# Kernel tuning notes

Hardware: AMD Instinct MI355X
Metric: run time of the kernel (lower is better)

## Reference

```python
"""One inference step (DEPTH trunk layers) of a hybrid autoregressive decoder shared by a prompt group and a sample group.

Layer (post-norm, DeepNorm residual scaling, macaron half-step FFNs):
  x <- LN1(ALPHA*x + 0.5*SwiGLU_1(x))
  x <- LN2(ALPHA*x + Mixer(x))
  x <- LN3(ALPHA*x + 0.5*SwiGLU_2(x))
Mixer: one combined input projection whose columns are split into
  [gMLP u | gMLP v | RG-LRU x-branch | RG-LRU gate branch | memory cross-attn query | 3 branch gates],
  three parallel branches (chunked causal spatial gating unit, Griffin recurrent block with conv4 + RG-LRU,
  4-head cross-attention into 256 memory tokens), each projected to D_MODEL, merged by per-channel sigmoid
  gates computed from the input, then one output projection.

Inputs: x_prompt (BATCH, SEQ, D_MODEL); x_sample (DEC_BATCH, DEC_SEQ, D_MODEL); mem_prompt (BATCH, N_MEM, D_MODEL);
  cache_mem_k, cache_mem_v (DEPTH, DEC_BATCH, N_MEM, XA_HEADS, XA_HEAD_DIM);
  state_conv (DEPTH, DEC_BATCH, CONV_W-1, BR_W); state_lru_h (DEPTH, DEC_BATCH, BR_W); weights with a leading DEPTH axis.
Returns the tuple
  (y_prompt (BATCH, SEQ, D_MODEL), y_sample (DEC_BATCH, DEC_SEQ, D_MODEL),
   new_mem_k_prompt (DEPTH, BATCH, N_MEM, XA_HEADS, XA_HEAD_DIM), new_mem_v_prompt (same),
   new_conv_prompt (DEPTH, BATCH, CONV_W-1, BR_W), new_lru_h_prompt (DEPTH, BATCH, BR_W),
   new_conv_sample (DEPTH, DEC_BATCH, CONV_W-1, BR_W), new_lru_h_sample (DEPTH, DEC_BATCH, BR_W),
   new_gmlp_v_sample (DEPTH, DEC_BATCH, DEC_SEQ, BR_W))
"""
import jax, jax.numpy as jnp
from jax import lax

D_MODEL = 2048
BATCH = 4
SEQ = 2048
DEPTH = 1
DEC_BATCH = 128
DEC_SEQ = 1

BR_W = D_MODEL // 2
N_BRANCH = 3
GMLP_GROUPS = 4
CHUNK = 128
LRU_BLOCKS = 8
LRU_BLOCK = BR_W // LRU_BLOCKS
CONV_W = 4
LRU_C = 8.0
N_MEM = 256
XA_HEADS = 4
XA_HEAD_DIM = BR_W // XA_HEADS
D_FF = 5632
IN_COLS = 5 * BR_W + N_BRANCH * D_MODEL
LN_EPS = 1e-5
ALPHA = (2.0 * DEPTH) ** 0.25
BETA = (8.0 * DEPTH) ** -0.25


def layer_norm(x, g, b):
    xf = x.astype(jnp.float32)
    mu = jnp.mean(xf, axis=-1, keepdims=True)
    var = jnp.mean(jnp.square(xf - mu), axis=-1, keepdims=True)
    return ((xf - mu) * lax.rsqrt(var + LN_EPS) * g.astype(jnp.float32) + b.astype(jnp.float32)).astype(x.dtype)


def swiglu_ffn(x, w_gu, w_down):
    g, u = jnp.split(x @ w_gu, 2, axis=-1)
    return (jax.nn.silu(g) * u) @ w_down


def chunk_spatial_gate(u, v, w_s, b_s):
    bsz, t, c = v.shape
    cl = min(t, CHUNK)
    pad = (-t) % cl
    vp = jnp.pad(v, ((0, 0), (0, pad), (0, 0)))
    nc = (t + pad) // cl
    vc = vp.reshape(bsz, nc, cl, GMLP_GROUPS, c // GMLP_GROUPS)
    mask = jnp.tril(jnp.ones((cl, cl), dtype=bool))
    w = jnp.where(mask, w_s[:, :cl, :cl], jnp.zeros((), w_s.dtype))
    s = jnp.einsum('gts,bnsgc->bntgc', w, vc) + b_s[:, :cl].T[None, None, :, :, None]
    s = s.reshape(bsz, nc * cl, c)[:, :t]
    return u * s


def causal_conv(x, buf, w, b):
    t = x.shape[1]
    xp = jnp.concatenate([buf.astype(x.dtype), x], axis=1)
    out = b
    for k in range(CONV_W):
        out = out + xp[:, k:k + t] * w[k]
    return out, xp[:, -(CONV_W - 1):]


def rg_lru(x, h0, w_a, b_a, w_x, b_x, lam):
    bsz, t, c = x.shape
    xb = x.reshape(bsz, t, LRU_BLOCKS, LRU_BLOCK)
    r = jax.nn.sigmoid((jnp.einsum('btki,kij->btkj', xb, w_a).reshape(bsz, t, c) + b_a).astype(jnp.float32))
    i = jax.nn.sigmoid((jnp.einsum('btki,kij->btkj', xb, w_x).reshape(bsz, t, c) + b_x).astype(jnp.float32))
    log_a = -LRU_C * r * jax.nn.softplus(-lam.astype(jnp.float32))
    a = jnp.exp(log_a)
    bterm = jnp.sqrt(-jnp.expm1(2.0 * log_a)) * (i * x.astype(jnp.float32))
    bterm = bterm.at[:, 0].add(a[:, 0] * h0.astype(jnp.float32))

    def combine(p, q):
        a1, b1 = p
        a2, b2 = q
        return a1 * a2, a2 * b1 + b2

    _, h = lax.associative_scan(combine, (a, bterm), axis=1)
    return h.astype(x.dtype), h[:, -1].astype(x.dtype)


def cross_attention(q, k, v):
    s = jnp.einsum('bthd,bmhd->bhtm', q, k).astype(jnp.float32) * (XA_HEAD_DIM ** -0.5)
    p = jax.nn.softmax(s, axis=-1).astype(v.dtype)
    return jnp.einsum('bhtm,bmhd->bthd', p, v)


def memory_kv(mem, g, b, w_kv):
    bsz = mem.shape[0]
    k, v = jnp.split(layer_norm(mem, g, b) @ w_kv, 2, axis=-1)
    return (k.reshape(bsz, N_MEM, XA_HEADS, XA_HEAD_DIM), v.reshape(bsz, N_MEM, XA_HEADS, XA_HEAD_DIM))


def token_mixer(x, mem_k, mem_v, conv_buf, h0, p):
    bsz, t, _ = x.shape
    z = x @ p['w_in']
    u, v, rx, rg, q, gl = jnp.split(z, [BR_W, 2 * BR_W, 3 * BR_W, 4 * BR_W, 5 * BR_W], axis=-1)
    u = jax.nn.gelu(u)
    v = layer_norm(jax.nn.gelu(v), p['gmlp_ln_g'], p['gmlp_ln_b'])
    y_gmlp = chunk_spatial_gate(u, v, p['gmlp_w_s'], p['gmlp_b_s'])
    xc, new_buf = causal_conv(rx, conv_buf, p['conv_w'], p['conv_b'])
    h, h_last = rg_lru(xc, h0, p['lru_w_a'], p['lru_b_a'], p['lru_w_x'], p['lru_b_x'], p['lru_lambda'])
    y_lru = jax.nn.gelu(rg) * h
    y_xa = cross_attention(q.reshape(bsz, t, XA_HEADS, XA_HEAD_DIM), mem_k, mem_v).reshape(bsz, t, BR_W)
    ys = jnp.stack([y_gmlp, y_lru, y_xa], axis=2)
    proj = jnp.einsum('btkc,kcd->btkd', ys, p['w_branch'])
    gates = jax.nn.sigmoid(gl.reshape(bsz, t, N_BRANCH, D_MODEL) + p['gate_b'])
    merged = jnp.einsum('btkd,btkd->btd', gates, proj)
    return merged @ p['w_out'], v, new_buf, h_last


def decoder_layer(x, mem_k, mem_v, conv_buf, h0, p):
    x = layer_norm(ALPHA * x + 0.5 * swiglu_ffn(x, p['ffn1_w_gu'], p['ffn1_w_down']), p['ln1_g'], p['ln1_b'])
    m, v_rows, new_buf, h_last = token_mixer(x, mem_k, mem_v, conv_buf, h0, p)
    x = layer_norm(ALPHA * x + m, p['ln2_g'], p['ln2_b'])
    x = layer_norm(ALPHA * x + 0.5 * swiglu_ffn(x, p['ffn2_w_gu'], p['ffn2_w_down']), p['ln3_g'], p['ln3_b'])
    return x, v_rows, new_buf, h_last


def _nrm(key, shape, scale):
    return scale * jax.random.normal(key, shape, jnp.float32)


def _gain(key, shape):
    return 1.0 + _nrm(key, shape, 0.02)


def setup_inputs(seed: int = 0) -> dict:
    key = jax.random.key(seed)
    ks = list(jax.random.split(key, 48))
    L, D = DEPTH, D_MODEL
    x_prompt = _nrm(ks[0], (BATCH, SEQ, D), 1.0)
    x_sample = _nrm(ks[1], (DEC_BATCH, DEC_SEQ, D), 1.0)
    mem_prompt = _nrm(ks[2], (BATCH, N_MEM, D), 1.0)
    cache_mem_k = _nrm(ks[3], (L, DEC_BATCH, N_MEM, XA_HEADS, XA_HEAD_DIM), 1.0)
    cache_mem_v = _nrm(ks[4], (L, DEC_BATCH, N_MEM, XA_HEADS, XA_HEAD_DIM), BETA)
    state_conv = _nrm(ks[5], (L, DEC_BATCH, CONV_W - 1, BR_W), 1.0)
    state_lru_h = _nrm(ks[6], (L, DEC_BATCH, BR_W), 0.5)
    ffn1_w_gu = _nrm(ks[7], (L, D, 2 * D_FF), BETA * D ** -0.5)
    ffn1_w_down = _nrm(ks[8], (L, D_FF, D), BETA * D_FF ** -0.5)
    ln1_g = _gain(ks[9], (L, D))
    ln1_b = _nrm(ks[10], (L, D), 0.02)
    w_in = _nrm(ks[11], (L, D, IN_COLS), D ** -0.5)
    gate_b = _nrm(ks[12], (L, N_BRANCH, D), 0.1)
    gmlp_ln_g = _gain(ks[13], (L, BR_W))
    gmlp_ln_b = _nrm(ks[14], (L, BR_W), 0.02)
    gmlp_w_s = _nrm(ks[15], (L, GMLP_GROUPS, CHUNK, CHUNK), CHUNK ** -0.5)
    gmlp_b_s = 1.0 + _nrm(ks[16], (L, GMLP_GROUPS, CHUNK), 0.1)
    conv_w = _nrm(ks[17], (L, CONV_W, BR_W), CONV_W ** -0.5)
    conv_b = _nrm(ks[18], (L, BR_W), 0.02)
    lru_w_a = _nrm(ks[19], (L, LRU_BLOCKS, LRU_BLOCK, LRU_BLOCK), LRU_BLOCK ** -0.5)
    lru_b_a = _nrm(ks[20], (L, BR_W), 0.02)
    lru_w_x = _nrm(ks[21], (L, LRU_BLOCKS, LRU_BLOCK, LRU_BLOCK), LRU_BLOCK ** -0.5)
    lru_b_x = _nrm(ks[22], (L, BR_W), 0.02)
    a_c = jax.random.uniform(ks[23], (L, BR_W), jnp.float32, 0.9, 0.999)
    a_base = a_c ** (1.0 / LRU_C)
    lru_lambda = jnp.log(a_base) - jnp.log1p(-a_base)
    mem_ln_g = _gain(ks[24], (L, D))
    mem_ln_b = _nrm(ks[25], (L, D), 0.02)
    w_mem_kv = jnp.concatenate([_nrm(ks[26], (L, D, BR_W), D ** -0.5),
                                _nrm(ks[27], (L, D, BR_W), BETA * D ** -0.5)], axis=-1)
    w_branch = _nrm(ks[28], (L, N_BRANCH, BR_W, D), BETA * BR_W ** -0.5)
    w_out = _nrm(ks[29], (L, D, D), BETA * D ** -0.5)
    ln2_g = _gain(ks[30], (L, D))
    ln2_b = _nrm(ks[31], (L, D), 0.02)
    ffn2_w_gu = _nrm(ks[32], (L, D, 2 * D_FF), BETA * D ** -0.5)
    ffn2_w_down = _nrm(ks[33], (L, D_FF, D), BETA * D_FF ** -0.5)
    ln3_g = _gain(ks[34], (L, D))
    ln3_b = _nrm(ks[35], (L, D), 0.02)
    return {'x_prompt': x_prompt, 'x_sample': x_sample, 'mem_prompt': mem_prompt,
            'cache_mem_k': cache_mem_k, 'cache_mem_v': cache_mem_v,
            'state_conv': state_conv, 'state_lru_h': state_lru_h,
            'ffn1_w_gu': ffn1_w_gu, 'ffn1_w_down': ffn1_w_down, 'ln1_g': ln1_g, 'ln1_b': ln1_b,
            'w_in': w_in, 'gate_b': gate_b, 'gmlp_ln_g': gmlp_ln_g, 'gmlp_ln_b': gmlp_ln_b,
            'gmlp_w_s': gmlp_w_s, 'gmlp_b_s': gmlp_b_s, 'conv_w': conv_w, 'conv_b': conv_b,
            'lru_w_a': lru_w_a, 'lru_b_a': lru_b_a, 'lru_w_x': lru_w_x, 'lru_b_x': lru_b_x,
            'lru_lambda': lru_lambda, 'mem_ln_g': mem_ln_g, 'mem_ln_b': mem_ln_b, 'w_mem_kv': w_mem_kv,
            'w_branch': w_branch, 'w_out': w_out, 'ln2_g': ln2_g, 'ln2_b': ln2_b,
            'ffn2_w_gu': ffn2_w_gu, 'ffn2_w_down': ffn2_w_down, 'ln3_g': ln3_g, 'ln3_b': ln3_b}


def reference(x_prompt, x_sample, mem_prompt, cache_mem_k, cache_mem_v, state_conv, state_lru_h,
              ffn1_w_gu, ffn1_w_down, ln1_g, ln1_b, w_in, gate_b, gmlp_ln_g, gmlp_ln_b, gmlp_w_s, gmlp_b_s,
              conv_w, conv_b, lru_w_a, lru_b_a, lru_w_x, lru_b_x, lru_lambda, mem_ln_g, mem_ln_b, w_mem_kv,
              w_branch, w_out, ln2_g, ln2_b, ffn2_w_gu, ffn2_w_down, ln3_g, ln3_b):
    xp, xs = x_prompt, x_sample
    bsz_p = x_prompt.shape[0]
    mk_p, mv_p, cb_p, hh_p, cb_s, hh_s, vr_s = [], [], [], [], [], [], []
    for l in range(DEPTH):
        p = {'ffn1_w_gu': ffn1_w_gu[l], 'ffn1_w_down': ffn1_w_down[l], 'ln1_g': ln1_g[l], 'ln1_b': ln1_b[l],
             'w_in': w_in[l], 'gate_b': gate_b[l], 'gmlp_ln_g': gmlp_ln_g[l], 'gmlp_ln_b': gmlp_ln_b[l],
             'gmlp_w_s': gmlp_w_s[l], 'gmlp_b_s': gmlp_b_s[l], 'conv_w': conv_w[l], 'conv_b': conv_b[l],
             'lru_w_a': lru_w_a[l], 'lru_b_a': lru_b_a[l], 'lru_w_x': lru_w_x[l], 'lru_b_x': lru_b_x[l],
             'lru_lambda': lru_lambda[l], 'w_branch': w_branch[l], 'w_out': w_out[l],
             'ln2_g': ln2_g[l], 'ln2_b': ln2_b[l], 'ffn2_w_gu': ffn2_w_gu[l], 'ffn2_w_down': ffn2_w_down[l],
             'ln3_g': ln3_g[l], 'ln3_b': ln3_b[l]}
        k_p, v_p = memory_kv(mem_prompt, mem_ln_g[l], mem_ln_b[l], w_mem_kv[l])
        zbuf = jnp.zeros((bsz_p, CONV_W - 1, BR_W), xp.dtype)
        zh = jnp.zeros((bsz_p, BR_W), xp.dtype)
        xp, _, nb_p, nh_p = decoder_layer(xp, k_p, v_p, zbuf, zh, p)
        xs, vrows_s, nb_s, nh_s = decoder_layer(xs, cache_mem_k[l], cache_mem_v[l], state_conv[l], state_lru_h[l], p)
        mk_p.append(k_p)
        mv_p.append(v_p)
        cb_p.append(nb_p)
        hh_p.append(nh_p)
        cb_s.append(nb_s)
        hh_s.append(nh_s)
        vr_s.append(vrows_s)
    return (xp, xs, jnp.stack(mk_p), jnp.stack(mv_p), jnp.stack(cb_p), jnp.stack(hh_p),
            jnp.stack(cb_s), jnp.stack(hh_s), jnp.stack(vr_s))
```

## Files before the change

### kernel.hip

```cpp
#include <hip/hip_runtime.h>
#include <hip/hip_cooperative_groups.h>
#include <cstdio>
#include <cstdint>
namespace cg = cooperative_groups;

#define LAS __attribute__((address_space(3)))
typedef unsigned short bf16_t;
typedef short bf16x8 __attribute__((ext_vector_type(8)));
typedef short bf16x4 __attribute__((ext_vector_type(4)));
typedef float f32x4 __attribute__((ext_vector_type(4)));
typedef float f32x2 __attribute__((ext_vector_type(2)));
typedef unsigned u32x4 __attribute__((ext_vector_type(4)));
typedef unsigned u32x2 __attribute__((ext_vector_type(2)));

constexpr int D = 2048, FF = 5632, BW = 1024, NZ = 11264;
constexpr int MP = 8192, MS = 128, MR = MP + MS, MPAD = 8448;
constexpr int SEQ = 2048, NB = 4, NMEM = 256, NH = 4, HD = 256;
constexpr float LN_EPS = 1e-5f;
constexpr float ALPHA = 1.189207115002721f;
constexpr int NTHREADS = 512, NWAVES = 8;

constexpr int XCD_BAR_WORDS_ = 3456;
constexpr size_t al256(size_t x) { return (x + 255) & ~(size_t)255; }
constexpr size_t WS_WGU1 = 0;
constexpr size_t WS_WD1 = WS_WGU1 + al256((size_t)NZ * D * 2);
constexpr size_t WS_WIN = WS_WD1 + al256((size_t)D * FF * 2);
constexpr size_t WS_WKV = WS_WIN + al256((size_t)NZ * D * 2);
constexpr size_t WS_WBR = WS_WKV + al256((size_t)D * D * 2);
constexpr size_t WS_WOUT = WS_WBR + al256((size_t)3 * D * BW * 2);
constexpr size_t WS_WGU2 = WS_WOUT + al256((size_t)D * D * 2);
constexpr size_t WS_WD2 = WS_WGU2 + al256((size_t)NZ * D * 2);
constexpr size_t WS_WLRU = WS_WD2 + al256((size_t)D * FF * 2);
constexpr size_t WS_WSP = WS_WLRU + al256((size_t)8 * 256 * 128 * 2);
constexpr size_t WS_XB = WS_WSP + al256((size_t)4 * 128 * 128 * 2);
constexpr size_t WS_ZH = WS_XB + al256((size_t)MPAD * D * 2);
constexpr size_t WS_Y = WS_ZH + al256((size_t)MPAD * NZ * 2);
constexpr size_t WS_X1 = WS_Y + al256((size_t)MPAD * D * 4);
constexpr size_t WS_VP = WS_X1 + al256((size_t)MPAD * D * 4);
constexpr size_t WS_HL = WS_VP + al256((size_t)MPAD * BW * 2);
constexpr size_t WS_AC = WS_HL + al256((size_t)MP * BW * 4);
constexpr size_t WS_SUM = WS_AC + al256((size_t)MP * BW * 4);
constexpr size_t WS_YS = WS_SUM + al256((size_t)64 * 2 * BW * 4);
constexpr size_t WS_MEMLN = WS_YS + al256((size_t)MPAD * 3 * BW * 2);
constexpr size_t WS_KB = WS_MEMLN + al256((size_t)1024 * D * 2);
constexpr size_t WS_VT = WS_KB + al256((size_t)1024 * 1024 * 2);
constexpr size_t WS_BAR = WS_VT + al256((size_t)1024 * 1024 * 2);
constexpr size_t WS_END = WS_BAR + al256((size_t)XCD_BAR_WORDS_ * 4);

constexpr size_t O_Y = 0;
constexpr size_t O_MK = (size_t)MR * D;
constexpr size_t O_MV = O_MK + (size_t)1024 * 1024;
constexpr size_t O_CP = O_MV + (size_t)1024 * 1024;
constexpr size_t O_HP = O_CP + (size_t)4 * 3 * 1024;
constexpr size_t O_CS = O_HP + (size_t)4 * 1024;
constexpr size_t O_HS = O_CS + (size_t)128 * 3 * 1024;
constexpr size_t O_VS = O_HS + (size_t)128 * 1024;
constexpr size_t O_END = O_VS + (size_t)128 * 1024;

constexpr int LDS_BYTES = 159744;

struct Params { const float* in[35]; float* out; unsigned char* ws; };
enum { I_XP = 0, I_XS, I_MEM, I_CK, I_CV, I_SCONV, I_SLRU, I_GU1, I_DN1, I_LN1G, I_LN1B, I_WIN, I_GATEB, I_GLNG, I_GLNB, I_WS, I_BS, I_CONVW, I_CONVB,
       I_LWA, I_LBA, I_LWX, I_LBX, I_LAM, I_MLNG, I_MLNB, I_WKV, I_WBR, I_WOUT, I_LN2G, I_LN2B, I_GU2, I_DN2, I_LN3G, I_LN3B };

__device__ __forceinline__ unsigned cvt_pk_bf16(float lo, float hi) { unsigned r; asm volatile("v_cvt_pk_bf16_f32 %0, %1, %2" : "=v"(r) : "v"(lo), "v"(hi)); return r; }
__device__ __forceinline__ float bf2f(unsigned short b) { return __uint_as_float(((unsigned)b) << 16); }
__device__ __forceinline__ float bflo(unsigned w) { return __uint_as_float(w << 16); }
__device__ __forceinline__ float bfhi(unsigned w) { return __uint_as_float(w & 0xffff0000u); }
__device__ __forceinline__ float sigmoidf_(float x) { return __builtin_amdgcn_rcpf(1.0f + __expf(-x)); }
__device__ __forceinline__ float siluf_(float x) { return x * sigmoidf_(x); }
__device__ __forceinline__ float gelu_tanh(float x) { return x * sigmoidf_(1.5957691216057308f * (x + 0.044715f * x * x * x)); }
__device__ __forceinline__ float wave_sum(float v) {
#pragma unroll
    for (int o = 1; o < 64; o <<= 1) v += __shfl_xor(v, o);
    return v;
}
__device__ __forceinline__ float wave_max(float v) {
#pragma unroll
    for (int o = 1; o < 64; o <<= 1) v = fmaxf(v, __shfl_xor(v, o));
    return v;
}

namespace pg8 {
constexpr int BM = 256, BK = 64, HALF = 128, HTB = HALF * BK * 2, STAGE_BYTES = 8 * HTB, NXCD = 8, WGM = 8;
__host__ __device__ __forceinline__ int lds_byte(int r, int c) { const int st = (r >> 4) * 2 + (c >> 5), rr = r & 15, cc = c & 31, ob = rr * 64 + cc * 2; return st * 1024 + (ob ^ (((ob >> 9) & 1) << 5)); }
__host__ __device__ __forceinline__ void stage_rc(int b, int& R, int& C) { const int st = b / 1024, sb = b % 1024, swz = sb ^ (((sb >> 9) & 1) << 5); R = (st >> 1) * 16 + swz / 64; C = (st & 1) * 32 + (swz % 64) / 2; }
__host__ __device__ __forceinline__ int perm32(int rho) { const int n = rho >> 4, i = rho & 15; return 8 * (i >> 2) + 4 * n + (i & 3); }

struct Unit { const char* A; const char* B; int pm, pn, kind; };

__device__ __forceinline__ void tile_of(int wgid, int nM, int nN, int& pm, int& pn) {
    const int nwg = nM * nN;
    { const int q = nwg / NXCD, r = nwg % NXCD, xcd = wgid % NXCD, off = wgid / NXCD; wgid = (xcd < r ? xcd * (q + 1) : r * (q + 1) + (xcd - r) * q) + off; }
    const int nig = WGM * nN, gid = wgid / nig, fm = gid * WGM, gsz = (nM - fm) < WGM ? (nM - fm) : WGM;
    pm = fm + ((wgid % nig) % gsz); pn = (wgid % nig) / gsz;
}
struct PlainSched {
    const bf16_t* A; const bf16_t* Bt; int nM, nN, lda, ldb, G, c;
    __device__ __forceinline__ bool next(int i, Unit& u) const {
        const int L = i * G + c; if (L >= nM * nN) return false;
        tile_of(L, nM, nN, u.pm, u.pn); u.kind = 0;
        u.A = (const char*)(A + (size_t)u.pm * BM * lda); u.B = (const char*)(Bt + (size_t)u.pn * BM * ldb); return true;
    }
};
struct WinSched {
    const bf16_t* XB_; const bf16_t* WIN_; const bf16_t* MEMLN_; const bf16_t* WKV_; int G, c;
    __device__ __forceinline__ bool next(int i, Unit& u) const {
        const int L = i * G + c; constexpr int NZU = 33 * 44;
        if (L < NZU) { tile_of(L, 33, 44, u.pm, u.pn); u.kind = 0; u.A = (const char*)(XB_ + (size_t)u.pm * BM * D); u.B = (const char*)(WIN_ + (size_t)u.pn * BM * D); return true; }
        if (L < NZU + 32) { const int j = L - NZU; u.pm = j >> 3; u.pn = j & 7; u.kind = 1; u.A = (const char*)(MEMLN_ + (size_t)u.pm * BM * D); u.B = (const char*)(WKV_ + (size_t)u.pn * BM * D); return true; }
        if (L < NZU + 48) { const int j = L - NZU - 32; u.pm = j >> 2; u.pn = j & 3; u.kind = 2; u.A = (const char*)(WKV_ + (size_t)(1024 + u.pm * BM) * D); u.B = (const char*)(MEMLN_ + (size_t)u.pn * BM * D); return true; }
        return false;
    }
};
struct BranchSched {
    const bf16_t* YS_; const bf16_t* WBR_; int G, c;
    __device__ __forceinline__ bool next(int i, Unit& u) const {
        const int t = (i / 3) * G + c, k = i % 3; if (t >= 256) return false;
        tile_of(t, 32, 8, u.pm, u.pn); u.kind = k;
        u.A = (const char*)(YS_ + (size_t)u.pm * BM * (3 * BW) + k * BW); u.B = (const char*)(WBR_ + (size_t)k * D * BW + (size_t)u.pn * BM * BW); return true;
    }
};

template <class Sched, class Epi, bool ALIGN_EPI, bool SP2>
__device__ __forceinline__ void gemm_phase(LAS unsigned char* lds, const int K, const int lda, const int ldb, const Sched& S, const Epi& E) {
    int tid = threadIdx.x; asm volatile("" : "+v"(tid));
    const int wid = __builtin_amdgcn_readfirstlane(tid >> 6), lane = tid & 63, wr = wid >> 2, wc = wid & 3, fr = lane & 15, fq = lane >> 4;
    const int nt = K / BK;
    unsigned voffA[2], voffB[2];
#pragma unroll
    for (int i = 0; i < 2; ++i) { int R, C; stage_rc(tid * 16 + i * 8192, R, C); const int Rb = Epi::PERM ? ((R & ~31) + perm32(R & 31)) : R;
        voffA[i] = (unsigned)(R * lda + C) * 2u; voffB[i] = (unsigned)(Rb * ldb + C) * 2u; }
    const size_t kstep = (size_t)(BK * 2);
    const size_t hstepA = (size_t)HALF * lda * 2, hstepB = (size_t)HALF * ldb * 2;
    const unsigned ldsw = (unsigned)wid * 1024u;
    const int aoff = lds_byte(wr * 64 + fr, fq * 8), boff = lds_byte(wc * 32 + fr, fq * 8);
#define PG8_SA(b, h) (((b) * 2 + (h)) * HTB)
#define PG8_SB(b, h) ((4 + (b) * 2 + (h)) * HTB)
#define PG8_STAGE(bufoff, gbase, voff) do { _Pragma("unroll") for (int _i = 0; _i < 2; ++_i) \
        __builtin_amdgcn_global_load_lds((const unsigned*)((const char*)(gbase) + (voff)[_i]), (LAS unsigned*)(lds + (bufoff) + ldsw + _i * 8192), 16, 0, 0); } while (0)
#define PG8_LDA(dst, b, h) do { _Pragma("unroll") for (int m = 0; m < 4; ++m) _Pragma("unroll") for (int k = 0; k < 2; ++k) dst[m][k] = *(const LAS bf16x8*)(lds + PG8_SA(b, h) + aoff + m * 2048 + k * 1024); } while (0)
#define PG8_LDB(dst, b, h) do { _Pragma("unroll") for (int n = 0; n < 2; ++n) _Pragma("unroll") for (int k = 0; k < 2; ++k) dst[n][k] = *(const LAS bf16x8*)(lds + PG8_SB(b, h) + boff + n * 2048 + k * 1024); } while (0)
#define PG8_MMA(ai, bj, At, Bt) do { __builtin_amdgcn_s_setprio(1); _Pragma("unroll") for (int m = 0; m < 4; ++m) _Pragma("unroll") for (int n = 0; n < 2; ++n) _Pragma("unroll") for (int k = 0; k < 2; ++k) \
        acc[ai][bj][m][n] = __builtin_amdgcn_mfma_f32_16x16x32_bf16(Bt[n][k], At[m][k], acc[ai][bj][m][n], 0, 0, 0); __builtin_amdgcn_s_setprio(0); } while (0)
#define PG8_WAIT_V(n) asm volatile("s_waitcnt vmcnt(" #n ")" ::: "memory")
#define PG8_WAIT_L(n) asm volatile("s_waitcnt lgkmcnt(" #n ")" ::: "memory")
#define PG8_BAR __builtin_amdgcn_s_barrier()
#define PG8_SCHED __builtin_amdgcn_sched_barrier(0)
    Unit cur, nxt; int ui = 0;
    if (!S.next(0, cur)) return;
    f32x4 acc[2][2][4][2];
#pragma unroll
    for (int a = 0; a < 2; ++a)
#pragma unroll
        for (int b = 0; b < 2; ++b)
#pragma unroll
            for (int m = 0; m < 4; ++m)
#pragma unroll
                for (int n = 0; n < 2; ++n) acc[a][b][m][n] = (f32x4){0.f, 0.f, 0.f, 0.f};
    bf16x8 At[4][2], B0[2][2], B1[2][2];
    const char* cA = cur.A; const char* cB = cur.B;
    if constexpr (SP2) {
        PG8_STAGE(PG8_SB(0, 0), cB, voffB); PG8_STAGE(PG8_SB(0, 1), cB + hstepB, voffB); PG8_STAGE(PG8_SA(0, 0), cA, voffA); PG8_STAGE(PG8_SA(0, 1), cA + hstepA, voffA);
        if (wr == 1) PG8_BAR;
        PG8_WAIT_V(2); PG8_BAR;
        PG8_STAGE(PG8_SB(1, 0), cB + kstep, voffB); PG8_STAGE(PG8_SA(1, 0), cA + kstep, voffA); PG8_STAGE(PG8_SB(1, 1), cB + hstepB + kstep, voffB);
        PG8_WAIT_V(6); PG8_BAR;
    } else {
        PG8_STAGE(PG8_SB(0, 0), cB, voffB); PG8_STAGE(PG8_SA(0, 0), cA, voffA); PG8_STAGE(PG8_SB(0, 1), cB + hstepB, voffB); PG8_STAGE(PG8_SA(0, 1), cA + hstepA, voffA);
        if (wr == 1) PG8_BAR;
        PG8_WAIT_V(4); PG8_BAR;
        PG8_STAGE(PG8_SB(1, 0), cB + kstep, voffB); PG8_STAGE(PG8_SA(1, 0), cA + kstep, voffA); PG8_STAGE(PG8_SB(1, 1), cB + hstepB + kstep, voffB);
        PG8_WAIT_V(6); PG8_BAR;
    }
    for (;;) {
        const bool has_next = S.next(ui + 1, nxt);
        const char* nA = has_next ? nxt.A : cA; const char* nB = has_next ? nxt.B : cB;
        for (int t = 0; t < nt; t += 2) {
            const bool last = (t == nt - 2);
            const char* a1 = cA + (size_t)(t + 1) * kstep;
            const char* a2 = last ? nA : cA + (size_t)(t + 2) * kstep; const char* b2 = last ? nB : cB + (size_t)(t + 2) * kstep;
            const char* a3 = a2 + kstep; const char* b3 = b2 + kstep;
            if constexpr (SP2) {
            PG8_LDB(B0, 0, 0); PG8_LDB(B1, 0, 1); PG8_SCHED; PG8_LDA(At, 0, 0); PG8_STAGE(PG8_SA(1, 1), a1 + hstepA, voffA);
            PG8_WAIT_V(8); PG8_WAIT_L(0); PG8_BAR; PG8_MMA(0, 0, At, B0); PG8_MMA(0, 1, At, B1); PG8_BAR; PG8_SCHED;
            PG8_LDA(At, 0, 1); PG8_STAGE(PG8_SB(0, 0), b2, voffB); PG8_STAGE(PG8_SB(0, 1), b2 + hstepB, voffB); PG8_STAGE(PG8_SA(0, 0), a2, voffA);
            PG8_WAIT_V(8); PG8_WAIT_L(0); PG8_BAR; PG8_MMA(1, 0, At, B0); PG8_MMA(1, 1, At, B1); PG8_BAR; PG8_SCHED;
            PG8_LDB(B0, 1, 0); PG8_LDB(B1, 1, 1); PG8_SCHED; PG8_LDA(At, 1, 0); PG8_STAGE(PG8_SA(0, 1), a2 + hstepA, voffA);
            PG8_WAIT_V(8); PG8_WAIT_L(0); PG8_BAR; PG8_MMA(0, 0, At, B0); PG8_MMA(0, 1, At, B1); PG8_BAR; PG8_SCHED;
            PG8_LDA(At, 1, 1); PG8_STAGE(PG8_SB(1, 0), b3, voffB); PG8_STAGE(PG8_SB(1, 1), b3 + hstepB, voffB); PG8_STAGE(PG8_SA(1, 0), a3, voffA);
            PG8_WAIT_V(8); PG8_WAIT_L(0); PG8_BAR; PG8_MMA(1, 0, At, B0); PG8_MMA(1, 1, At, B1); PG8_BAR; PG8_SCHED;
            } else {
            PG8_LDB(B0, 0, 0); PG8_SCHED; PG8_LDA(At, 0, 0); PG8_STAGE(PG8_SA(1, 1), a1 + hstepA, voffA);
            PG8_WAIT_L(8); PG8_BAR; PG8_WAIT_L(0); PG8_MMA(0, 0, At, B0); PG8_BAR; PG8_SCHED;
            PG8_LDB(B1, 0, 1); PG8_STAGE(PG8_SB(0, 0), b2, voffB);
            PG8_BAR; PG8_WAIT_L(0); PG8_MMA(0, 1, At, B1); PG8_BAR;
            PG8_LDA(At, 0, 1); PG8_STAGE(PG8_SA(0, 0), a2, voffA);
            PG8_BAR; PG8_WAIT_L(0); PG8_MMA(1, 0, At, B0); PG8_BAR; PG8_SCHED;
            PG8_STAGE(PG8_SB(0, 1), b2 + hstepB, voffB);
            PG8_WAIT_V(6); PG8_BAR; PG8_MMA(1, 1, At, B1); PG8_BAR;
            PG8_LDB(B0, 1, 0); PG8_SCHED; PG8_LDA(At, 1, 0); PG8_STAGE(PG8_SA(0, 1), a2 + hstepA, voffA);
            PG8_WAIT_L(8); PG8_BAR; PG8_WAIT_L(0); PG8_MMA(0, 0, At, B0); PG8_BAR; PG8_SCHED;
            PG8_LDB(B1, 1, 1); PG8_STAGE(PG8_SB(1, 0), b3, voffB);
            PG8_BAR; PG8_WAIT_L(0); PG8_MMA(0, 1, At, B1); PG8_BAR;
            PG8_LDA(At, 1, 1); PG8_STAGE(PG8_SA(1, 0), a3, voffA);
            PG8_BAR; PG8_WAIT_L(0); PG8_MMA(1, 0, At, B0); PG8_BAR; PG8_SCHED;
            PG8_STAGE(PG8_SB(1, 1), b3 + hstepB, voffB);
            PG8_WAIT_V(6); PG8_BAR; PG8_MMA(1, 1, At, B1); PG8_BAR;
            }
        }
        if constexpr (ALIGN_EPI) { if (wr == 0) PG8_BAR; }
        E(acc, cur, wr, wc, fr, fq);
        if (!has_next) break;
        bool keep = false;
        if constexpr (Epi::CAN_KEEP) keep = (cur.kind < 2);
        if (!keep) {
#pragma unroll
        for (int a = 0; a < 2; ++a)
#pragma unroll
            for (int b = 0; b < 2; ++b)
#pragma unroll
                for (int m = 0; m < 4; ++m)
#pragma unroll
                    for (int n = 0; n < 2; ++n) acc[a][b][m][n] = (f32x4){0.f, 0.f, 0.f, 0.f};
        }
        cur = nxt; cA = nA; cB = nB; ++ui;
        if constexpr (ALIGN_EPI) { if (wr == 1) PG8_BAR; }
    }
    PG8_WAIT_V(0);
    if constexpr (!ALIGN_EPI) { if (wr == 0) PG8_BAR; }
    PG8_BAR;
#undef PG8_SA
#undef PG8_SB
#undef PG8_STAGE
#undef PG8_LDA
#undef PG8_LDB
#undef PG8_MMA
#undef PG8_WAIT_V
#undef PG8_WAIT_L
#undef PG8_BAR
#undef PG8_SCHED
}


struct EpiSwiglu {
    static constexpr bool PERM = true, CAN_KEEP = false;
    bf16_t* H; int ldh;
    __device__ __forceinline__ void operator()(const f32x4 (&acc)[2][2][4][2], const Unit& u, int wr, int wc, int fr, int fq) const {
        const int row0 = u.pm * BM + wr * 64 + fr, col0 = u.pn * HALF + wc * 32 + 8 * fq;
#pragma unroll
        for (int ai = 0; ai < 2; ++ai)
#pragma unroll
            for (int m = 0; m < 4; ++m) {
                bf16_t* rowp = H + (size_t)(row0 + ai * HALF + m * 16) * ldh + col0;
                f32x4 v0, v1;
#pragma unroll
                for (int j = 0; j < 4; ++j) { v0[j] = siluf_(acc[ai][0][m][0][j]) * acc[ai][1][m][0][j]; v1[j] = siluf_(acc[ai][0][m][1][j]) * acc[ai][1][m][1][j]; }
                u32x4 w; w.x = cvt_pk_bf16(v0[0], v0[1]); w.y = cvt_pk_bf16(v0[2], v0[3]); w.z = cvt_pk_bf16(v1[0], v1[1]); w.w = cvt_pk_bf16(v1[2], v1[3]);
                *(u32x4*)rowp = w;
            }
    }
};
struct EpiResid {
    static constexpr bool PERM = false, CAN_KEEP = false;
    float* Y; const float* res; float alpha, scale; bool stream;
    __device__ __forceinline__ void operator()(const f32x4 (&acc)[2][2][4][2], const Unit& u, int wr, int wc, int fr, int fq) const {
        const int row0 = u.pm * BM + wr * 64 + fr, col0 = u.pn * BM + wc * 32 + 4 * fq;
#pragma unroll
        for (int ai = 0; ai < 2; ++ai)
#pragma unroll
            for (int m2 = 0; m2 < 2; ++m2) {
                f32x4 xv[2][2][2];
#pragma unroll
                for (int mm = 0; mm < 2; ++mm)
#pragma unroll
                    for (int bj = 0; bj < 2; ++bj)
#pragma unroll
                        for (int n = 0; n < 2; ++n) { const f32x4* rp = (const f32x4*)(res + (size_t)(row0 + ai * HALF + (2 * m2 + mm) * 16) * D + col0 + bj * HALF + n * 16); xv[mm][bj][n] = stream ? __builtin_nontemporal_load(rp) : *rp; }
#pragma unroll
                for (int mm = 0; mm < 2; ++mm)
#pragma unroll
                    for (int bj = 0; bj < 2; ++bj)
#pragma unroll
                        for (int n = 0; n < 2; ++n) *(f32x4*)(Y + (size_t)(row0 + ai * HALF + (2 * m2 + mm) * 16) * D + col0 + bj * HALF + n * 16) = xv[mm][bj][n] * alpha + acc[ai][bj][2 * m2 + mm][n] * scale;
            }
    }
};
struct EpiWin {
    static constexpr bool PERM = true, CAN_KEEP = false;
    bf16_t* Z; const LAS float* gate_b; float* outK; float* outV; bf16_t* KB; bf16_t* VT;
    __device__ __forceinline__ void operator()(const f32x4 (&acc)[2][2][4][2], const Unit& u, int wr, int wc, int fr, int fq) const {
        const int row0 = u.pm * BM + wr * 64 + fr, col0 = u.pn * BM + wc * 32 + 8 * fq;
        if (u.kind == 0) {
            const int mode = (u.pn < 8) ? 1 : (u.pn < 12) ? 0 : (u.pn < 16) ? 1 : (u.pn < 20) ? 0 : 2;
            f32x4 gb[2][2];
#pragma unroll
            for (int bj = 0; bj < 2; ++bj)
#pragma unroll
                for (int n = 0; n < 2; ++n) gb[bj][n] = (mode == 2) ? *(const LAS f32x4*)(gate_b + (col0 - 5120) + bj * HALF + 4 * n) : (f32x4){0.f, 0.f, 0.f, 0.f};
#pragma unroll
            for (int ai = 0; ai < 2; ++ai)
#pragma unroll
                for (int m = 0; m < 4; ++m) {
                    bf16_t* rowp = Z + (size_t)(row0 + ai * HALF + m * 16) * NZ + col0;
#pragma unroll
                    for (int bj = 0; bj < 2; ++bj) {
                        f32x4 v0 = acc[ai][bj][m][0], v1 = acc[ai][bj][m][1];
                        if (mode == 1) {
#pragma unroll
                            for (int j = 0; j < 4; ++j) { v0[j] = gelu_tanh(v0[j]); v1[j] = gelu_tanh(v1[j]); }
                        } else if (mode == 2) {
#pragma unroll
                            for (int j = 0; j < 4; ++j) { v0[j] = sigmoidf_(v0[j] + gb[bj][0][j]); v1[j] = sigmoidf_(v1[j] + gb[bj][1][j]); }
                        }
                        u32x4 w; w.x = cvt_pk_bf16(v0[0], v0[1]); w.y = cvt_pk_bf16(v0[2], v0[3]); w.z = cvt_pk_bf16(v1[0], v1[1]); w.w = cvt_pk_bf16(v1[2], v1[3]);
                        *(u32x4*)(rowp + bj * HALF) = w;
                    }
                }
        } else if (u.kind == 1) {
            const bool isk = u.pn < 4; const int c0 = col0 - (isk ? 0 : 1024);
            float* ob = isk ? outK : outV;
#pragma unroll
            for (int ai = 0; ai < 2; ++ai)
#pragma unroll
                for (int m = 0; m < 4; ++m) {
                    const size_t off = (size_t)(row0 + ai * HALF + m * 16) * 1024 + c0;
#pragma unroll
                    for (int bj = 0; bj < 2; ++bj) {
                        const f32x4 v0 = acc[ai][bj][m][0], v1 = acc[ai][bj][m][1];
                        __builtin_nontemporal_store(v0, (f32x4*)(ob + off + bj * HALF)); __builtin_nontemporal_store(v1, (f32x4*)(ob + off + bj * HALF + 4));
                        if (isk) { u32x4 w; w.x = cvt_pk_bf16(v0[0], v0[1]); w.y = cvt_pk_bf16(v0[2], v0[3]); w.z = cvt_pk_bf16(v1[0], v1[1]); w.w = cvt_pk_bf16(v1[2], v1[3]); *(u32x4*)(KB + off + bj * HALF) = w; }
                    }
                }
        } else {
#pragma unroll
            for (int ai = 0; ai < 2; ++ai)
#pragma unroll
                for (int m = 0; m < 4; ++m) {
                    bf16_t* rowp = VT + (size_t)(row0 + ai * HALF + m * 16) * 1024 + col0;
#pragma unroll
                    for (int bj = 0; bj < 2; ++bj) {
                        const f32x4 v0 = acc[ai][bj][m][0], v1 = acc[ai][bj][m][1];
                        u32x4 w; w.x = cvt_pk_bf16(v0[0], v0[1]); w.y = cvt_pk_bf16(v0[2], v0[3]); w.z = cvt_pk_bf16(v1[0], v1[1]); w.w = cvt_pk_bf16(v1[2], v1[3]);
                        *(u32x4*)(rowp + bj * HALF) = w;
                    }
                }
        }
    }
};
struct EpiMerge {
    static constexpr bool PERM = true, CAN_KEEP = true;
    const bf16_t* Z; bf16_t* MB;
    __device__ __forceinline__ void operator()(f32x4 (&acc)[2][2][4][2], const Unit& u, int wr, int wc, int fr, int fq) const {
        const int row0 = u.pm * BM + wr * 64 + fr, col0 = u.pn * BM + wc * 32 + 8 * fq;
        const bool last = (u.kind == 2);
        const int koff = 5120 + u.kind * 2048, noff = last ? 0 : 2048;
#pragma unroll
        for (int ai = 0; ai < 2; ++ai)
#pragma unroll
            for (int m2 = 0; m2 < 2; ++m2) {
                u32x4 ga[2][2], gb[2][2];
#pragma unroll
                for (int mm = 0; mm < 2; ++mm)
#pragma unroll
                    for (int bj = 0; bj < 2; ++bj) {
                        const bf16_t* zp = Z + (size_t)(row0 + ai * HALF + (2 * m2 + mm) * 16) * NZ + koff + col0 + bj * HALF;
                        ga[mm][bj] = *(const u32x4*)zp;
                        gb[mm][bj] = *(const u32x4*)(zp + noff);
                    }
#pragma unroll
                for (int mm = 0; mm < 2; ++mm)
#pragma unroll
                    for (int bj = 0; bj < 2; ++bj) {
                        const int m = 2 * m2 + mm;
                        const u32x4 a4 = ga[mm][bj], b4 = gb[mm][bj];
                        f32x4 g0 = (f32x4){bflo(a4.x), bfhi(a4.x), bflo(a4.y), bfhi(a4.y)}, g1 = (f32x4){bflo(a4.z), bfhi(a4.z), bflo(a4.w), bfhi(a4.w)};
                        const f32x4 h0 = (f32x4){bflo(b4.x), bfhi(b4.x), bflo(b4.y), bfhi(b4.y)}, h1 = (f32x4){bflo(b4.z), bfhi(b4.z), bflo(b4.w), bfhi(b4.w)};
#pragma unroll
                        for (int j = 0; j < 4; ++j) {
                            g0[j] = fmaxf(g0[j], 1e-6f) * (last ? 1.0f : __builtin_amdgcn_rcpf(fmaxf(h0[j], 1e-6f)));
                            g1[j] = fmaxf(g1[j], 1e-6f) * (last ? 1.0f : __builtin_amdgcn_rcpf(fmaxf(h1[j], 1e-6f)));
                        }
                        acc[ai][bj][m][0] *= g0; acc[ai][bj][m][1] *= g1;
                        if (last) {
                            const f32x4 v0 = acc[ai][bj][m][0], v1 = acc[ai][bj][m][1];
                            u32x4 w; w.x = cvt_pk_bf16(v0[0], v0[1]); w.y = cvt_pk_bf16(v0[2], v0[3]); w.z = cvt_pk_bf16(v1[0], v1[1]); w.w = cvt_pk_bf16(v1[2], v1[3]);
                            *(u32x4*)(MB + (size_t)(row0 + ai * HALF + m * 16) * D + col0 + bj * HALF) = w;
                        }
                    }
            }
    }
};
}

#ifndef PHMASK
#define PHMASK 0xFFFFFFFFu
#endif
#ifndef GREP
#define GREP 1
#endif
#ifndef NREP
#define NREP 1
#endif
#define PHON(n) (((PHMASK) >> (n)) & 1u)
#define LDS_WAIT() asm volatile("s_waitcnt lgkmcnt(0)" ::: "memory")

__device__ __forceinline__ void transpose_item(const float* W, int N, bf16_t* WT, int ldk, int k0, int n0, int dst_row0, LAS float* scr, int lane) {
    f32x4 v[8];
    const int n4 = (lane & 7) * 4, kr = lane >> 3;
#pragma unroll
    for (int i = 0; i < 8; ++i) v[i] = __builtin_nontemporal_load((const f32x4*)(W + (size_t)(k0 + kr + 8 * i) * N + n0 + n4));
#pragma unroll
    for (int i = 0; i < 8; ++i) { LAS float* d = scr + (kr + 8 * i) * 33 + n4; d[0] = v[i][0]; d[1] = v[i][1]; d[2] = v[i][2]; d[3] = v[i][3]; }
    LDS_WAIT(); asm volatile("" ::: "memory");
    const int c = lane & 7;
#pragma unroll
    for (int j = 0; j < 4; ++j) { const int n = (lane >> 3) + 8 * j; const LAS float* s = scr + (8 * c) * 33 + n;
        u32x4 o; o.x = cvt_pk_bf16(s[0 * 33], s[1 * 33]); o.y = cvt_pk_bf16(s[2 * 33], s[3 * 33]); o.z = cvt_pk_bf16(s[4 * 33], s[5 * 33]); o.w = cvt_pk_bf16(s[6 * 33], s[7 * 33]);
        *(u32x4*)(WT + (size_t)(dst_row0 + n) * ldk + k0 + 8 * c) = o; }
    LDS_WAIT(); asm volatile("" ::: "memory");
}
__device__ __forceinline__ void ln_row(const float* yrow, const float* g, const float* b, float* of, bf16_t* ob, int lane) {
    f32x4 v[8]; float s = 0.f;
#pragma unroll
    for (int j = 0; j < 8; ++j) { v[j] = *(const f32x4*)(yrow + 4 * lane + 256 * j); s += (v[j][0] + v[j][1]) + (v[j][2] + v[j][3]); }
    const float mean = wave_sum(s) * (1.f / D); float s2 = 0.f;
#pragma unroll
    for (int j = 0; j < 8; ++j) { v[j] = v[j] - mean; s2 += (v[j][0] * v[j][0] + v[j][1] * v[j][1]) + (v[j][2] * v[j][2] + v[j][3] * v[j][3]); }
    const float rstd = 1.0f / sqrtf(wave_sum(s2) * (1.f / D) + LN_EPS);
#pragma unroll
    for (int j = 0; j < 8; ++j) {
        const f32x4 gg = *(const f32x4*)(g + 4 * lane + 256 * j), bb = *(const f32x4*)(b + 4 * lane + 256 * j);
        const f32x4 o = v[j] * rstd * gg + bb;
        if (of) __builtin_nontemporal_store(o, (f32x4*)(of + 4 * lane + 256 * j));
        if (ob) { u32x2 w; w.x = cvt_pk_bf16(o[0], o[1]); w.y = cvt_pk_bf16(o[2], o[3]); *(u32x2*)(ob + 4 * lane + 256 * j) = w; }
    }
}

#define XB_TMO      128
#define XB_XCNT(j)  (256  + 64 * (j))
#define XB_XSUB(j)  (1280 + 64 * (j))
#define XB_XGEN(j)  (2304 + 64 * (j))
#define XB_TOP      3328
#define XB_TOPGEN   3392
#define XCD_BAR_WORDS 3456
#define XB_SPIN_CAP (1u << 22)
__device__ __forceinline__ unsigned xb_ld(unsigned* p)              { return __hip_atomic_load(p, __ATOMIC_RELAXED, __HIP_MEMORY_SCOPE_AGENT); }
__device__ __forceinline__ unsigned xb_add(unsigned* p, unsigned v) { return __hip_atomic_fetch_add(p, v, __ATOMIC_RELAXED, __HIP_MEMORY_SCOPE_AGENT); }
__device__ __forceinline__ unsigned xb_xcc_id() { return (unsigned)__builtin_amdgcn_s_getreg((3 << 11) | 20) & 0xFu; }
#define XB_SPIN(cond, bar) do { unsigned _sp = 0; while (cond) { __builtin_amdgcn_s_sleep(1); \
    if ((++_sp & 255u) == 0u) { if (xb_ld(&(bar)[XB_TMO])) break; if (_sp > XB_SPIN_CAP) { atomicAdd(&(bar)[XB_TMO], 1u); break; } } } } while (0)
struct XcdBarrier { unsigned* bar; unsigned x; volatile LAS unsigned* st; };
__device__ __forceinline__ XcdBarrier xcd_barrier_post(unsigned* bar, volatile LAS unsigned* st) {
    XcdBarrier b; b.bar = bar; b.x = xb_xcc_id(); b.st = st;
    if (threadIdx.x == 0) (void)xb_add(&bar[XB_XCNT(b.x)], 1u);
    return b;
}
__device__ __forceinline__ void xcd_barrier_complete(unsigned* bar, unsigned x, unsigned& nloc, unsigned& nx) {
    const unsigned G = gridDim.x * gridDim.y * gridDim.z;
    unsigned sum, cnt, mine, sp = 0u;
    for (;;) {
        sum = 0u; cnt = 0u; mine = 0u;
#pragma unroll
        for (unsigned j = 0; j < 16; ++j) { const unsigned c = xb_ld(&bar[XB_XCNT(j)]); sum += c; cnt += (c > 0u) ? 1u : 0u; mine = (j == x) ? c : mine; }
        if (sum == G) break;
        __builtin_amdgcn_s_sleep(1);
        if ((++sp & 255u) == 0u) { if (xb_ld(&bar[XB_TMO])) break; if (sp > XB_SPIN_CAP) { atomicAdd(&bar[XB_TMO], 1u); break; } }
    }
    nloc = mine > 0u ? mine : 1u; nx = cnt > 0u ? cnt : 1u;
}
__device__ __forceinline__ void xcd_barrier(const XcdBarrier& b) {
    asm volatile("s_waitcnt vmcnt(0)" ::: "memory");
    __syncthreads();
    if (threadIdx.x == 0) {
        unsigned* bar = b.bar;
        __builtin_amdgcn_s_waitcnt(0);
        unsigned nloc = b.st[0], nx = b.st[1];
        if (nloc == 0u) { xcd_barrier_complete(bar, b.x, nloc, nx); b.st[0] = nloc; b.st[1] = nx; }
        const unsigned old = xb_add(&bar[XB_XSUB(b.x)], 1u);
        const unsigned gen = old / nloc;
        if (old + 1u == (gen + 1u) * nloc) {
            __builtin_amdgcn_fence(__ATOMIC_RELEASE, "agent");
            asm volatile("s_waitcnt vmcnt(0)" ::: "memory");
            const unsigned og = xb_add(&bar[XB_TOP], 1u);
            const unsigned tg = og / nx;
            if (og + 1u == (tg + 1u) * nx) xb_add(&bar[XB_TOPGEN], 1u);
            else XB_SPIN(xb_ld(&bar[XB_TOPGEN]) == tg, bar);
            __builtin_amdgcn_fence(__ATOMIC_ACQUIRE, "agent");
            xb_add(&bar[XB_XGEN(b.x)], 1u);
            asm volatile("s_waitcnt vmcnt(0)" ::: "memory");
        } else {
            XB_SPIN(xb_ld(&bar[XB_XGEN(b.x)]) == gen, bar);
            __builtin_amdgcn_fence(__ATOMIC_ACQUIRE, "agent");
            asm volatile("s_waitcnt vmcnt(0)" ::: "memory");
        }
    }
    __syncthreads();
}

template <int MODE>
__device__ __forceinline__ void skinny(LAS unsigned char* lds, int bid, int G, int wave, int lane, const bf16_t* A, int lda, const bf16_t* Bt, int ldb, int K,
                                       float* Ys, const float* res, float alpha, float scale, const bf16_t* Zs, bf16_t* MBs) {
    const int fr = lane & 15, fq = lane >> 4, tw = wave & 3, kh = wave >> 2;
    LAS f32x4* red = (LAS f32x4*)lds;
    for (int T0 = bid * 4; T0 < 1024; T0 += G * 4) {
        const int T = T0 + tw, rt = T >> 7, ct = T & 127;
        f32x4 tot = (f32x4){0.f, 0.f, 0.f, 0.f};
        if (MODE == 0) {
            const int kb = kh * (K / 2);
            const bf16_t* ap = A + (size_t)(rt * 16 + fr) * lda + kb + fq * 8;
            const bf16_t* bp = Bt + (size_t)(ct * 16 + fr) * ldb + kb + fq * 8;
#pragma unroll 16
            for (int ks = 0; ks < K / 64; ++ks) {
                const bf16x8 af = *(const bf16x8*)(ap + ks * 32), bfv = *(const bf16x8*)(bp + ks * 32);
                tot = __builtin_amdgcn_mfma_f32_16x16x32_bf16(bfv, af, tot, 0, 0, 0);
            }
        } else {
#pragma unroll
            for (int k = 0; k < 3; ++k) {
                const int kb = kh * (BW / 2);
                const bf16_t* ap = A + (size_t)(rt * 16 + fr) * lda + k * BW + kb + fq * 8;
                const bf16_t* bp = Bt + (size_t)k * D * BW + (size_t)(ct * 16 + fr) * ldb + kb + fq * 8;
                f32x4 acc = (f32x4){0.f, 0.f, 0.f, 0.f};
#pragma unroll 8
                for (int ks = 0; ks < BW / 64; ++ks) {
                    const bf16x8 af = *(const bf16x8*)(ap + ks * 32), bfv = *(const bf16x8*)(bp + ks * 32);
                    acc = __builtin_amdgcn_mfma_f32_16x16x32_bf16(bfv, af, acc, 0, 0, 0);
                }
                const u32x2 gw = *(const u32x2*)(Zs + (size_t)(rt * 16 + fr) * NZ + 5120 + k * 2048 + ct * 16 + 4 * fq);
                tot += acc * (f32x4){bflo(gw.x), bfhi(gw.x), bflo(gw.y), bfhi(gw.y)};
            }
        }
        if (kh == 1) red[tw * 64 + lane] = tot;
        __syncthreads();
        if (kh == 0) {
            tot += red[tw * 64 + lane];
            const size_t off = (size_t)(rt * 16 + fr) * D + ct * 16 + 4 * fq;
            if (MODE == 0) { const f32x4 xv = *(const f32x4*)(res + off); *(f32x4*)(Ys + off) = xv * alpha + tot * scale; }
            else { u32x2 w; w.x = cvt_pk_bf16(tot[0], tot[1]); w.y = cvt_pk_bf16(tot[2], tot[3]); *(u32x2*)(MBs + off) = w; }
        }
        __syncthreads();
    }
}

#define WGU1 ((bf16_t*)(P.ws + WS_WGU1))
#define WD1 ((bf16_t*)(P.ws + WS_WD1))
#define WIN ((bf16_t*)(P.ws + WS_WIN))
#define WKV ((bf16_t*)(P.ws + WS_WKV))
#define WBR ((bf16_t*)(P.ws + WS_WBR))
#define WOUT ((bf16_t*)(P.ws + WS_WOUT))
#define WGU2 ((bf16_t*)(P.ws + WS_WGU2))
#define WD2 ((bf16_t*)(P.ws + WS_WD2))
#define WLRU ((bf16_t*)(P.ws + WS_WLRU))
#define WSP ((bf16_t*)(P.ws + WS_WSP))
#define XB ((bf16_t*)(P.ws + WS_XB))
#define Z ((bf16_t*)(P.ws + WS_ZH))
#define H ((bf16_t*)(P.ws + WS_ZH))
#define Y ((float*)(P.ws + WS_Y))
#define X1 ((float*)(P.ws + WS_X1))
#define VP ((bf16_t*)(P.ws + WS_VP))
#define HL ((float*)(P.ws + WS_HL))
#define AC ((float*)(P.ws + WS_AC))
#define SUM ((float*)(P.ws + WS_SUM))
#define YS ((bf16_t*)(P.ws + WS_YS))
#define MEMLN ((bf16_t*)(P.ws + WS_MEMLN))
#define KB ((bf16_t*)(P.ws + WS_KB))
#define VT ((bf16_t*)(P.ws + WS_VT))
__device__ __forceinline__ void p5d_sample_attn(const Params& P, LAS unsigned char* lds, int bid, int G, int tid_in) {
    int tid = tid_in; asm volatile("" : "+v"(tid));
    const int lane = tid & 63, wave = __builtin_amdgcn_readfirstlane(tid >> 6);

        LAS float* sS = (LAS float*)(lds + 131072);
        LAS float* sO = (LAS float*)(lds + 131072 + 1024);
        const int vb = (G % 8 == 0) ? (bid & 7) * (G >> 3) + (bid >> 3) : bid;
        for (int it = vb; it < 512; it += G) {
            const int b = it >> 2, h = it & 3;
            const u32x2 qw = *(const u32x2*)(Z + (size_t)(MP + b) * NZ + 4096 + h * HD + 4 * lane);
            const f32x4 q = (f32x4){bflo(qw.x), bfhi(qw.x), bflo(qw.y), bfhi(qw.y)};
            const float* kbase = P.in[I_CK] + ((size_t)(b * NMEM + 32 * wave) * NH + h) * HD + 4 * lane;
            const float* vbase = P.in[I_CV] + ((size_t)(b * NMEM + 32 * wave) * NH + h) * HD + 4 * lane;
            float d[32];
#pragma unroll
            for (int mi = 0; mi < 32; ++mi) {
                const f32x4 kv = __builtin_nontemporal_load((const f32x4*)(kbase + (size_t)mi * (NH * HD)));
                d[mi] = (kv[0] * q[0] + kv[1] * q[1]) + (kv[2] * q[2] + kv[3] * q[3]);
                if (mi == 15) asm volatile("" ::: "memory");
            }
#pragma unroll
            for (int i = 0; i < 16; ++i) { const bool hi = (lane & 32) != 0; const float snd = hi ? d[i] : d[i + 16], kp = hi ? d[i + 16] : d[i]; d[i] = kp + __shfl_xor(snd, 32); }
#pragma unroll
            for (int i = 0; i < 8; ++i) { const bool hi = (lane & 16) != 0; const float snd = hi ? d[i] : d[i + 8], kp = hi ? d[i + 8] : d[i]; d[i] = kp + __shfl_xor(snd, 16); }
#pragma unroll
            for (int i = 0; i < 4; ++i) { const bool hi = (lane & 8) != 0; const float snd = hi ? d[i] : d[i + 4], kp = hi ? d[i + 4] : d[i]; d[i] = kp + __shfl_xor(snd, 8); }
#pragma unroll
            for (int i = 0; i < 2; ++i) { const bool hi = (lane & 4) != 0; const float snd = hi ? d[i] : d[i + 2], kp = hi ? d[i + 2] : d[i]; d[i] = kp + __shfl_xor(snd, 4); }
            { const bool hi = (lane & 2) != 0; const float snd = hi ? d[0] : d[1], kp = hi ? d[1] : d[0]; d[0] = kp + __shfl_xor(snd, 2); }
            d[0] += __shfl_xor(d[0], 1);
            if ((lane & 1) == 0) sS[32 * wave + (lane >> 1)] = d[0] * 0.0625f;
            f32x4 vv[16];
#pragma unroll
            for (int mi = 0; mi < 16; ++mi) vv[mi] = __builtin_nontemporal_load((const f32x4*)(vbase + (size_t)mi * (NH * HD)));
            __syncthreads();
            float mx = fmaxf(fmaxf(sS[lane], sS[lane + 64]), fmaxf(sS[lane + 128], sS[lane + 192]));
            mx = wave_max(mx);
            float sm = __expf(sS[lane] - mx) + __expf(sS[lane + 64] - mx) + __expf(sS[lane + 128] - mx) + __expf(sS[lane + 192] - mx);
            sm = wave_sum(sm);
            const float inv = 1.0f / sm;
            f32x4 o = (f32x4){0.f, 0.f, 0.f, 0.f};
            f32x4 vw[16];
#pragma unroll
            for (int mi = 0; mi < 16; ++mi) vw[mi] = __builtin_nontemporal_load((const f32x4*)(vbase + (size_t)(16 + mi) * (NH * HD)));
#pragma unroll
            for (int mi = 0; mi < 16; ++mi) { const float p = __expf(sS[32 * wave + mi] - mx) * inv; o += vv[mi] * p; }
#pragma unroll
            for (int mi = 0; mi < 16; ++mi) { const float p = __expf(sS[32 * wave + 16 + mi] - mx) * inv; o += vw[mi] * p; }
            *(LAS f32x4*)(sO + wave * 256 + 4 * lane) = o;
            __syncthreads();
            if (tid < 256) {
                float a = 0.f;
#pragma unroll
                for (int w = 0; w < 8; ++w) a += sO[w * 256 + tid];
                YS[(size_t)(MP + b) * 3072 + 2048 + h * HD + tid] = (bf16_t)(cvt_pk_bf16(a, 0.f) & 0xffffu);
            }
            __syncthreads();
        }
}

__global__ void __launch_bounds__(NTHREADS, 2) fwd_kernel(Params P) {
    extern __shared__ __attribute__((aligned(16))) unsigned char lds_raw[];
    LAS unsigned char* lds = (LAS unsigned char*)lds_raw;
    cg::grid_group grid = cg::this_grid();
    const int tid = threadIdx.x, lane = tid & 63, wave = __builtin_amdgcn_readfirstlane(tid >> 6);
    const int G = gridDim.x, bid = blockIdx.x;
    const int gw = bid * NWAVES + wave, NGW = G * NWAVES;
    float* out = P.out;
    volatile LAS unsigned* bst = (volatile LAS unsigned*)(lds + LDS_BYTES - 64);
    if (tid == 0) { bst[0] = 0u; bst[1] = 0u; }
    __syncthreads();
    const XcdBarrier gbar = xcd_barrier_post((unsigned*)(P.ws + WS_BAR), bst);
#define GRID_BAR() xcd_barrier(gbar)

    if (PHON(0)) {
        LAS float* scr = (LAS float*)(lds + wave * 16384);
        constexpr int IT_GU = (D / 64) * (NZ / 32), IT_DN = (FF / 64) * (D / 32), IT_SQ = (D / 64) * (D / 32), IT_BR = (BW / 64) * (D / 32), IT_LR = 2 * 4;
        constexpr int IT_TOTAL = 3 * IT_GU + 2 * IT_DN + 2 * IT_SQ + 3 * IT_BR + 16 * IT_LR;
        for (int it = gw; it < IT_TOTAL; it += NGW) {
            int r = it; const float* W; bf16_t* WT; int N, ldk, mode = 0;
            if (r < IT_GU) { W = P.in[I_WIN]; WT = WIN; N = NZ; ldk = D; }
            else if ((r -= IT_GU) < IT_SQ) { W = P.in[I_WKV]; WT = WKV; N = D; ldk = D; }
            else if ((r -= IT_SQ) < 3 * IT_BR) { const int k = r / IT_BR; r -= k * IT_BR; W = P.in[I_WBR] + (size_t)k * BW * D; WT = WBR + (size_t)k * D * BW; N = D; ldk = BW; }
            else if ((r -= 3 * IT_BR) < IT_SQ) { W = P.in[I_WOUT]; WT = WOUT; N = D; ldk = D; }
            else if ((r -= IT_SQ) < IT_GU) { W = P.in[I_GU2]; WT = WGU2; N = NZ; ldk = D; mode = 1; }
            else if ((r -= IT_GU) < IT_DN) { W = P.in[I_DN2]; WT = WD2; N = D; ldk = FF; }
            else if ((r -= IT_DN) < 16 * IT_LR) { const int m = r / IT_LR; r -= m * IT_LR; const int k = m >> 1, x = m & 1;
                W = (x ? P.in[I_LWX] : P.in[I_LWA]) + (size_t)k * 128 * 128; WT = WLRU + (size_t)k * 256 * 128 + x * 128 * 128; N = 128; ldk = 128; }
            else if ((r -= 16 * IT_LR) < IT_DN) { W = P.in[I_DN1]; WT = WD1; N = D; ldk = FF; }
            else { r -= IT_DN; W = P.in[I_GU1]; WT = WGU1; N = NZ; ldk = D; mode = 1; }
            const int nblk = N / 32, kb = r / nblk, nb = r % nblk, n0 = 32 * nb;
            int dr = n0;
            if (mode == 1) dr = (n0 < FF) ? (n0 / 128) * 256 + (n0 % 128) : ((n0 - FF) / 128) * 256 + 128 + ((n0 - FF) % 128);
            transpose_item(W, N, WT, ldk, 64 * kb, n0, dr, scr, lane);
        }
        for (int i = gw * 64 + lane; i < 4 * 128 * 128; i += NGW * 64) { const int t = (i >> 7) & 127, s = i & 127; const float w = P.in[I_WS][i]; WSP[i] = (bf16_t)(cvt_pk_bf16(s <= t ? w : 0.f, 0.f) & 0xffffu); }
        for (size_t i = (size_t)gw * 64 + lane; i < (size_t)MPAD * D / 8; i += (size_t)NGW * 64) {
            const size_t e = i * 8; const int r = (int)(e / D);
            u32x4 w = (u32x4){0u, 0u, 0u, 0u};
            if (r < MR) { const float* src = (r < MP) ? P.in[I_XP] + e : P.in[I_XS] + (e - (size_t)MP * D);
                const f32x4 a = __builtin_nontemporal_load((const f32x4*)src), b = __builtin_nontemporal_load((const f32x4*)(src + 4));
                w.x = cvt_pk_bf16(a[0], a[1]); w.y = cvt_pk_bf16(a[2], a[3]); w.z = cvt_pk_bf16(b[0], b[1]); w.w = cvt_pk_bf16(b[2], b[3]); }
            *(u32x4*)(XB + e) = w;
        }
        for (int r = gw; r < 1024; r += NGW) ln_row(P.in[I_MEM] + (size_t)r * D, P.in[I_MLNG], P.in[I_MLNB], nullptr, MEMLN + (size_t)r * D, lane);
    }
    if (P.ws == nullptr) grid.sync();
    GRID_BAR();

    if (PHON(1)) {
        pg8::PlainSched S{XB, WGU1, 33, 44, D, D, G, bid};
        pg8::EpiSwiglu E{H, FF};
        pg8::gemm_phase<pg8::PlainSched, pg8::EpiSwiglu, true, true>(lds, D, D, D, S, E);
    }
    GRID_BAR();
    if (PHON(2)) {
        skinny<0>(lds, bid, G, wave, lane, H + (size_t)MP * FF, FF, WD1, FF, FF, Y + (size_t)MP * D, P.in[I_XS], ALPHA, 0.5f, nullptr, nullptr);
        pg8::PlainSched S{H, WD1, 32, 8, FF, FF, G, bid};
        pg8::EpiResid E{Y, P.in[I_XP], ALPHA, 0.5f, true};
        pg8::gemm_phase<pg8::PlainSched, pg8::EpiResid, true, true>(lds, FF, FF, FF, S, E);
    }
    GRID_BAR();
    if (PHON(3)) for (int r = gw; r < MR; r += NGW) ln_row(Y + (size_t)r * D, P.in[I_LN1G], P.in[I_LN1B], X1 + (size_t)r * D, XB + (size_t)r * D, lane);
    GRID_BAR();

    if (PHON(4)) {
        LAS float* gbl = (LAS float*)(lds + 131072);
        for (int i = tid; i < 3 * D / 4; i += NTHREADS) *(LAS f32x4*)(gbl + 4 * i) = *(const f32x4*)(P.in[I_GATEB] + 4 * i);
        __syncthreads();
        pg8::WinSched S{XB, WIN, MEMLN, WKV, G, bid};
        pg8::EpiWin E{Z, gbl, out + O_MK, out + O_MV, KB, VT};
        pg8::gemm_phase<pg8::WinSched, pg8::EpiWin, true, true>(lds, D, D, D, S, E);
    }
    GRID_BAR();

    const bool dfirst_ = ((bid >> 5) & 1) != 0;
    if (dfirst_ && PHON(8)) p5d_sample_attn(P, lds, bid, G, tid);
    if (PHON(5)) for (int r = gw; r < MR; r += NGW) {
        const bf16_t* zr = Z + (size_t)r * NZ + 1024;
        float v[16]; float s = 0.f;
#pragma unroll
        for (int h = 0; h < 2; ++h) { const u32x4 w = *(const u32x4*)(zr + 8 * lane + 512 * h);
            v[8 * h + 0] = bflo(w.x); v[8 * h + 1] = bfhi(w.x); v[8 * h + 2] = bflo(w.y); v[8 * h + 3] = bfhi(w.y); v[8 * h + 4] = bflo(w.z); v[8 * h + 5] = bfhi(w.z); v[8 * h + 6] = bflo(w.w); v[8 * h + 7] = bfhi(w.w); }
#pragma unroll
        for (int j = 0; j < 16; ++j) s += v[j];
        const float mean = wave_sum(s) * (1.f / BW); float s2 = 0.f;
#pragma unroll
        for (int j = 0; j < 16; ++j) { v[j] -= mean; s2 += v[j] * v[j]; }
        const float rstd = 1.0f / sqrtf(wave_sum(s2) * (1.f / BW) + LN_EPS);
#pragma unroll
        for (int h = 0; h < 2; ++h) {
            const int c0 = 8 * lane + 512 * h; float o[8];
#pragma unroll
            for (int j = 0; j < 8; ++j) o[j] = v[8 * h + j] * rstd * P.in[I_GLNG][c0 + j] + P.in[I_GLNB][c0 + j];
            u32x4 w; w.x = cvt_pk_bf16(o[0], o[1]); w.y = cvt_pk_bf16(o[2], o[3]); w.z = cvt_pk_bf16(o[4], o[5]); w.w = cvt_pk_bf16(o[6], o[7]);
            *(u32x4*)(VP + (size_t)r * BW + c0) = w;
            if (r >= MP) { float* ov = out + O_VS + (size_t)(r - MP) * BW + c0; *(f32x4*)ov = (f32x4){o[0], o[1], o[2], o[3]}; *(f32x4*)(ov + 4) = (f32x4){o[4], o[5], o[6], o[7]}; }
        }
    }
    if (PHON(6)) {
        LAS bf16_t* XCB = (LAS bf16_t*)lds;
        LAS float* AARR = (LAS float*)lds;
        LAS float* XCF = (LAS float*)(lds + 65536);
        for (int it = bid; it < 65 * 8; it += G) {
            const int c = it >> 3, k = it & 7; const bool smp = (c == 64);
            const int r0 = c * 128, ch0 = k * 128;
            int lane_o = lane; asm volatile("" : "+v"(lane_o));
            const int fr = lane_o & 15, fq = lane_o >> 4, rh = wave >> 2, cq = wave & 3;
            bf16x8 wfr[4][4];
            {
                const bf16_t* wb = WLRU + (size_t)k * 256 * 128;
#pragma unroll
                for (int ct = 0; ct < 4; ++ct)
#pragma unroll
                    for (int ks = 0; ks < 4; ++ks) wfr[ct][ks] = *(const bf16x8*)(wb + (size_t)((ct >> 1) * 128 + 32 * cq + 16 * (ct & 1) + fr) * 128 + ks * 32 + fq * 8);
            }
            LAS float* prm = (LAS float*)(lds + 131072 + 4096);
            if (tid < 128) { prm[tid] = P.in[I_LBA][ch0 + tid]; prm[128 + tid] = P.in[I_LBX][ch0 + tid]; prm[256 + tid] = __logf(1.0f + __expf(-P.in[I_LAM][ch0 + tid])); }
            {
                const int c4 = (tid & 31) * 4, rg = tid >> 5;
                const int ch = ch0 + c4;
                const f32x4 w0 = *(const f32x4*)(P.in[I_CONVW] + 0 * BW + ch), w1 = *(const f32x4*)(P.in[I_CONVW] + 1 * BW + ch), w2 = *(const f32x4*)(P.in[I_CONVW] + 2 * BW + ch), w3 = *(const f32x4*)(P.in[I_CONVW] + 3 * BW + ch);
                const f32x4 cb = *(const f32x4*)(P.in[I_CONVB] + ch);
                if (!smp) {
                    const bool first = ((c & 15) == 0);
                    const int rs = rg * 8;
                    const bool hist = !(first && rs == 0);
                    u32x2 zr[11];
#pragma unroll
                    for (int i = 0; i < 11; ++i) { zr[i] = (u32x2){0u, 0u}; if (i >= 3 || hist) zr[i] = *(const u32x2*)(Z + (size_t)(r0 + rs - 3 + i) * NZ + 2048 + ch); }
#define ZF(i) ((f32x4){bflo(zr[i].x), bfhi(zr[i].x), bflo(zr[i].y), bfhi(zr[i].y)})
#pragma unroll
                    for (int i = 0; i < 8; ++i) {
                        const int row = rs + i;
                        const f32x4 x0 = ZF(i + 3);
                        const f32x4 xc = cb + w3 * x0 + w2 * ZF(i + 2) + w1 * ZF(i + 1) + w0 * ZF(i);
                        *(LAS f32x4*)(XCF + row * 128 + c4) = xc;
                        u32x2 w; w.x = cvt_pk_bf16(xc[0], xc[1]); w.y = cvt_pk_bf16(xc[2], xc[3]);
                        *(LAS u32x2*)(XCB + row * 136 + c4) = w;
                        if ((c & 15) == 15 && row >= 125) *(f32x4*)(out + O_CP + (size_t)((c >> 4) * 3 + (row - 125)) * BW + ch) = x0;
                    }
#undef ZF
                } else {
#pragma unroll 4
                    for (int i = 0; i < 8; ++i) {
                        const int row = rg * 8 + i;
                        const float* sc = P.in[I_SCONV] + (size_t)row * 3 * BW + ch;
                        const f32x4 b0 = *(const f32x4*)sc, b1 = *(const f32x4*)(sc + BW), b2 = *(const f32x4*)(sc + 2 * BW);
                        const u32x2 a = *(const u32x2*)(Z + (size_t)(MP + row) * NZ + 2048 + ch);
                        const f32x4 x0 = (f32x4){bflo(a.x), bfhi(a.x), bflo(a.y), bfhi(a.y)};
                        const f32x4 xc = cb + w3 * x0 + w2 * b2 + w1 * b1 + w0 * b0;
                        *(LAS f32x4*)(XCF + row * 128 + c4) = xc;
                        u32x2 w; w.x = cvt_pk_bf16(xc[0], xc[1]); w.y = cvt_pk_bf16(xc[2], xc[3]);
                        *(LAS u32x2*)(XCB + row * 136 + c4) = w;
                        float* oc = out + O_CS + (size_t)row * 3 * BW + ch;
                        *(f32x4*)oc = b1; *(f32x4*)(oc + BW) = b2; *(f32x4*)(oc + 2 * BW) = x0;
                    }
                }
            }
            __syncthreads();
            f32x4 ga[4][4];
#pragma unroll
            for (int rt = 0; rt < 4; ++rt)
#pragma unroll
                for (int ct = 0; ct < 4; ++ct) ga[rt][ct] = (f32x4){0.f, 0.f, 0.f, 0.f};
#pragma unroll
            for (int rt = 0; rt < 4; ++rt) {
                bf16x8 af[4];
#pragma unroll
                for (int ks = 0; ks < 4; ++ks) af[ks] = *(const LAS bf16x8*)(XCB + (64 * rh + 16 * rt + fr) * 136 + ks * 32 + fq * 8);
#pragma unroll
                for (int ct = 0; ct < 4; ++ct)
#pragma unroll
                    for (int ks = 0; ks < 4; ++ks) ga[rt][ct] = __builtin_amdgcn_mfma_f32_16x16x32_bf16(af[ks], wfr[ct][ks], ga[rt][ct], 0, 0, 0);
            }
            __syncthreads();
#pragma unroll
            for (int cl = 0; cl < 2; ++cl) {
                const int chl = 32 * cq + 16 * cl + fr, chg = ch0 + chl;
                const float ba = prm[chl], bx = prm[128 + chl], sp = prm[256 + chl];
#pragma unroll
                for (int rt = 0; rt < 4; ++rt)
#pragma unroll
                    for (int j = 0; j < 4; ++j) {
                        const int row = 64 * rh + 16 * rt + 4 * fq + j;
                        const float rr = sigmoidf_(ga[rt][cl][j] + ba), ii = sigmoidf_(ga[rt][2 + cl][j] + bx);
                        const float la = -8.0f * rr * sp;
                        const float a = __expf(la);
                        const float xc = XCF[row * 128 + chl];
                        const float bt = __builtin_amdgcn_sqrtf(fmaxf(1.0f - a * a, 0.f)) * (ii * xc);
                        if (smp) {
                            const float h = a * P.in[I_SLRU][(size_t)row * BW + chg] + bt;
                            out[O_HS + (size_t)row * BW + chg] = h;
                            const float rgv = bf2f(Z[(size_t)(MP + row) * NZ + 3072 + chg]);
                            YS[(size_t)(MP + row) * 3072 + 1024 + chg] = (bf16_t)(cvt_pk_bf16(rgv * h, 0.f) & 0xffffu);
                        } else {
                            AARR[row * 128 + chl] = a; XCF[row * 128 + chl] = bt;
                        }
                        if (j == 3) asm volatile("" ::: "memory");
                    }
            }
            __syncthreads();
            if (!smp) {
                {
                    LAS float* segA = (LAS float*)(lds + 131072); LAS float* segH = segA + 512;
                    const int seg = tid >> 7, chn = tid & 127;
                    float h = 0.f, pa = 1.f;
#pragma unroll 8
                    for (int i = 0; i < 32; ++i) { const int o = (32 * seg + i) * 128 + chn; const float a = AARR[o], b = XCF[o]; h = a * h + b; pa *= a; XCF[o] = h; AARR[o] = pa; }
                    segA[tid] = pa; segH[tid] = h;
                    __syncthreads();
                    float cA = 1.f, cH = 0.f;
                    for (int sg = 0; sg < seg; ++sg) { const float sa = segA[sg * 128 + chn]; cH = sa * cH + segH[sg * 128 + chn]; cA *= sa; }
                    if (seg > 0) {
#pragma unroll 8
                        for (int i = 0; i < 32; ++i) { const int o = (32 * seg + i) * 128 + chn; const float hl = XCF[o], pc = AARR[o]; XCF[o] = hl + pc * cH; AARR[o] = pc * cA; }
                    }
                    if (seg == 3) { SUM[(size_t)(c * 2 + 0) * BW + ch0 + chn] = pa * cA; SUM[(size_t)(c * 2 + 1) * BW + ch0 + chn] = h + pa * cH; }
                }
                __syncthreads();
#pragma unroll
                for (int i = 0; i < 8; ++i) { const int e = (i * 512 + tid) * 4, row = e >> 7, cc = e & 127;
                    *(f32x4*)(HL + (size_t)(r0 + row) * BW + ch0 + cc) = *(const LAS f32x4*)(XCF + e);
                    *(f32x4*)(AC + (size_t)(r0 + row) * BW + ch0 + cc) = *(const LAS f32x4*)(AARR + e); }
            }
            __syncthreads();
        }
    }
    if (PHON(7)) for (int it = bid; it < 256; it += G) {
        const int b = it >> 6, h = (it >> 4) & 3, qt = it & 15;
        int lane_o = lane; asm volatile("" : "+v"(lane_o));
        const int fr = lane_o & 15, fq = lane_o >> 4;
        const int row0 = b * SEQ + qt * 128 + wave * 16;
        bf16x8 qf[8];
#pragma unroll
        for (int ks = 0; ks < 8; ++ks) qf[ks] = *(const bf16x8*)(Z + (size_t)(row0 + fr) * NZ + 4096 + h * HD + ks * 32 + fq * 8);
        f32x4 s[16];
        LAS bf16_t* KL = (LAS bf16_t*)lds;
        __syncthreads();
        {
            const bf16_t* kb = KB + (size_t)(b * NMEM) * 1024 + h * HD;
            u32x4 t[16];
#pragma unroll
            for (int i = 0; i < 16; ++i) { const int e = tid + i * NTHREADS, m = e >> 5, c8 = (e & 31) * 8; t[i] = *(const u32x4*)(kb + (size_t)m * 1024 + c8); }
#pragma unroll
            for (int i = 0; i < 16; ++i) { const int e = tid + i * NTHREADS, m = e >> 5, c8 = (e & 31) * 8; *(LAS u32x4*)(KL + m * 264 + c8) = t[i]; }
        }
        asm volatile("" ::: "memory");
        u32x4 tv[16];
        {
            const bf16_t* vt0 = VT + (size_t)(h * HD) * 1024 + b * NMEM;
#pragma unroll
            for (int i = 0; i < 16; ++i) { const int e = tid + i * NTHREADS, dd = e >> 5, c8 = (e & 31) * 8; tv[i] = *(const u32x4*)(vt0 + (size_t)dd * 1024 + c8); }
        }
        __syncthreads();
#pragma unroll
        for (int mt = 0; mt < 16; ++mt) {
            s[mt] = (f32x4){0.f, 0.f, 0.f, 0.f};
#pragma unroll
            for (int ks = 0; ks < 8; ++ks) {
                const bf16x8 kf = *(const LAS bf16x8*)(KL + (mt * 16 + fr) * 264 + ks * 32 + fq * 8);
                s[mt] = __builtin_amdgcn_mfma_f32_16x16x32_bf16(kf, qf[ks], s[mt], 0, 0, 0);
            }
        }
        __syncthreads();
#pragma unroll
        for (int i = 0; i < 16; ++i) { const int e = tid + i * NTHREADS, dd = e >> 5, c8 = (e & 31) * 8; *(LAS u32x4*)(KL + dd * 264 + c8) = tv[i]; }
        float mx = -3.0e38f;
#pragma unroll
        for (int mt = 0; mt < 16; ++mt) mx = fmaxf(mx, fmaxf(fmaxf(s[mt][0], s[mt][1]), fmaxf(s[mt][2], s[mt][3])));
        mx = fmaxf(mx, __shfl_xor(mx, 16)); mx = fmaxf(mx, __shfl_xor(mx, 32));
        float sm = 0.f;
#pragma unroll
        for (int mt = 0; mt < 16; ++mt)
#pragma unroll
            for (int j = 0; j < 4; ++j) { const float p = __expf((s[mt][j] - mx) * 0.0625f); s[mt][j] = p; sm += p; }
        sm += __shfl_xor(sm, 16); sm += __shfl_xor(sm, 32);
        const float inv = 1.0f / sm;
        bf16x8 pf[8];
#pragma unroll
        for (int ks = 0; ks < 8; ++ks) {
            u32x4 w; w.x = cvt_pk_bf16(s[2 * ks][0], s[2 * ks][1]); w.y = cvt_pk_bf16(s[2 * ks][2], s[2 * ks][3]); w.z = cvt_pk_bf16(s[2 * ks + 1][0], s[2 * ks + 1][1]); w.w = cvt_pk_bf16(s[2 * ks + 1][2], s[2 * ks + 1][3]);
            pf[ks] = __builtin_bit_cast(bf16x8, w);
        }
        __syncthreads();
#pragma unroll 4
        for (int dt = 0; dt < 16; ++dt) {
            f32x4 o = (f32x4){0.f, 0.f, 0.f, 0.f};
#pragma unroll
            for (int ks = 0; ks < 8; ++ks) {
                const LAS bf16_t* vp = KL + (dt * 16 + fr) * 264 + ks * 32 + 4 * fq;
                const u32x2 lo = *(const LAS u32x2*)vp, hi = *(const LAS u32x2*)(vp + 16);
                const u32x4 w = (u32x4){lo.x, lo.y, hi.x, hi.y};
                o = __builtin_amdgcn_mfma_f32_16x16x32_bf16(__builtin_bit_cast(bf16x8, w), pf[ks], o, 0, 0, 0);
            }
            u32x2 w; w.x = cvt_pk_bf16(o[0] * inv, o[1] * inv); w.y = cvt_pk_bf16(o[2] * inv, o[3] * inv);
            *(u32x2*)(YS + (size_t)(row0 + fr) * 3072 + 2048 + h * HD + dt * 16 + 4 * fq) = w;
        }
    }
    if (!dfirst_ && PHON(8)) p5d_sample_attn(P, lds, bid, G, tid);
    GRID_BAR();

    if (PHON(9)) for (int it = bid; it < 256; it += G) {
        const int c = it >> 2, rq = it & 3, n = c & 15, cb = c & ~15;
        const int ch = 2 * tid;
        f32x2 carry = (f32x2){0.f, 0.f};
        {
            f32x2 pa[15], hh[15];
#pragma unroll
            for (int j = 0; j < 15; ++j) { pa[j] = (f32x2){1.f, 1.f}; hh[j] = (f32x2){0.f, 0.f};
                if (j < n) { pa[j] = *(const f32x2*)(SUM + (size_t)((cb + j) * 2 + 0) * BW + ch); hh[j] = *(const f32x2*)(SUM + (size_t)((cb + j) * 2 + 1) * BW + ch); } }
#pragma unroll
            for (int j = 0; j < 15; ++j) carry = pa[j] * carry + hh[j];
        }
#pragma unroll 8
        for (int i = 0; i < 32; ++i) {
            const int r = c * 128 + rq * 32 + i;
            const f32x2 hl = __builtin_nontemporal_load((const f32x2*)(HL + (size_t)r * BW + ch)), ac = __builtin_nontemporal_load((const f32x2*)(AC + (size_t)r * BW + ch));
            const f32x2 hv = hl + ac * carry;
            const unsigned rw = *(const unsigned*)(Z + (size_t)r * NZ + 3072 + ch);
            *(unsigned*)(YS + (size_t)r * 3072 + 1024 + ch) = cvt_pk_bf16(bflo(rw) * hv[0], bfhi(rw) * hv[1]);
            if (n == 15 && rq == 3 && i == 31) *(f32x2*)(out + O_HP + (size_t)(c >> 4) * BW + ch) = hv;
        }
    }
    if (PHON(10)) {
        LAS bf16_t* VL = (LAS bf16_t*)lds;
        for (int e = bid * NTHREADS + tid; e < MS * BW / 2; e += G * NTHREADS) {
            const int r = e / (BW / 2), c2 = (e % (BW / 2)) * 2, g = c2 >> 8;
            const float w00 = P.in[I_WS][(size_t)g * 128 * 128], b0 = P.in[I_BS][g * 128];
            const unsigned vw = *(const unsigned*)(VP + (size_t)(MP + r) * BW + c2), uw = *(const unsigned*)(Z + (size_t)(MP + r) * NZ + c2);
            *(unsigned*)(YS + (size_t)(MP + r) * 3072 + c2) = cvt_pk_bf16(bflo(uw) * (w00 * bflo(vw) + b0), bfhi(uw) * (w00 * bfhi(vw) + b0));
        }
        for (int it = bid; it < 256; it += G) {
            const int g = it & 3, cn = it >> 2;
            const int r0 = cn * 128;
            __syncthreads();
            {
                u32x4 vt8[8];
#pragma unroll
                for (int i = 0; i < 8; ++i) { const int e = tid + i * NTHREADS, s = e >> 5, c8 = (e & 31) * 8; vt8[i] = *(const u32x4*)(VP + (size_t)(r0 + s) * BW + g * 256 + c8); }
#pragma unroll
                for (int i = 0; i < 8; ++i) { const int e = tid + i * NTHREADS, s = e >> 5, c8 = (e & 31) * 8; *(LAS u32x4*)(VL + s * 264 + c8) = vt8[i]; }
            }
            __syncthreads();
            const int fr = lane & 15, fq = lane >> 4;
            bf16x8 vf[2][4];
#pragma unroll
            for (int ct = 0; ct < 2; ++ct)
#pragma unroll
                for (int ks = 0; ks < 4; ++ks) {
                    bf16x8 t;
#pragma unroll
                    for (int j = 0; j < 8; ++j) t[j] = (short)VL[(ks * 32 + fq * 8 + j) * 264 + (2 * wave + ct) * 16 + fr];
                    vf[ct][ks] = t;
                }
            const bf16_t* wsp = WSP + (size_t)g * 128 * 128;
            u32x2 uwp[8][2];
#pragma unroll
            for (int tt = 0; tt < 8; ++tt)
#pragma unroll
                for (int ct = 0; ct < 2; ++ct) uwp[tt][ct] = *(const u32x2*)(Z + (size_t)(r0 + tt * 16 + fr) * NZ + g * 256 + (2 * wave + ct) * 16 + 4 * fq);
#pragma unroll
            for (int tt = 0; tt < 8; ++tt) {
                f32x4 o0 = (f32x4){0.f, 0.f, 0.f, 0.f}, o1 = o0;
#pragma unroll
                for (int ks = 0; ks < 4; ++ks) {
                    const bf16x8 wf = *(const bf16x8*)(wsp + (size_t)(tt * 16 + fr) * 128 + ks * 32 + fq * 8);
                    o0 = __builtin_amdgcn_mfma_f32_16x16x32_bf16(vf[0][ks], wf, o0, 0, 0, 0);
                    o1 = __builtin_amdgcn_mfma_f32_16x16x32_bf16(vf[1][ks], wf, o1, 0, 0, 0);
                }
                if ((tt & 3) == 3) asm volatile("" ::: "memory");
                const int t = tt * 16 + fr; const float bs = P.in[I_BS][g * 128 + t];
                const size_t r = (size_t)(r0 + t);
#pragma unroll
                for (int ct = 0; ct < 2; ++ct) {
                    const f32x4 o = ct ? o1 : o0;
                    const int cc = g * 256 + (2 * wave + ct) * 16 + 4 * fq;
                    const u32x2 uw = uwp[tt][ct];
                    u32x2 w; w.x = cvt_pk_bf16(bflo(uw.x) * (o[0] + bs), bfhi(uw.x) * (o[1] + bs)); w.y = cvt_pk_bf16(bflo(uw.y) * (o[2] + bs), bfhi(uw.y) * (o[3] + bs));
                    *(u32x2*)(YS + r * 3072 + cc) = w;
                }
            }
        }
        __syncthreads();
    }
    GRID_BAR();

    if (PHON(11)) {
        skinny<1>(lds, bid, G, wave, lane, YS + (size_t)MP * 3 * BW, 3 * BW, WBR, BW, BW, nullptr, nullptr, 0.f, 0.f, Z + (size_t)MP * NZ, XB + (size_t)MP * D);
        pg8::BranchSched S{YS, WBR, G, bid};
        pg8::EpiMerge E{Z, XB};
        pg8::gemm_phase<pg8::BranchSched, pg8::EpiMerge, true, true>(lds, BW, 3 * BW, BW, S, E);
    }
    GRID_BAR();
    if (PHON(12)) {
        skinny<0>(lds, bid, G, wave, lane, XB + (size_t)MP * D, D, WOUT, D, D, Y + (size_t)MP * D, X1 + (size_t)MP * D, ALPHA, 1.0f, nullptr, nullptr);
        pg8::PlainSched S{XB, WOUT, 32, 8, D, D, G, bid};
        pg8::EpiResid E{Y, X1, ALPHA, 1.0f, false};
        pg8::gemm_phase<pg8::PlainSched, pg8::EpiResid, true, true>(lds, D, D, D, S, E);
    }
    GRID_BAR();
    if (PHON(13)) for (int r = gw; r < MR; r += NGW) ln_row(Y + (size_t)r * D, P.in[I_LN2G], P.in[I_LN2B], X1 + (size_t)r * D, XB + (size_t)r * D, lane);
    GRID_BAR();
    if (PHON(14)) {
        pg8::PlainSched S{XB, WGU2, 33, 44, D, D, G, bid};
        pg8::EpiSwiglu E{H, FF};
        pg8::gemm_phase<pg8::PlainSched, pg8::EpiSwiglu, true, true>(lds, D, D, D, S, E);
    }
    GRID_BAR();
    if (PHON(15)) {
        skinny<0>(lds, bid, G, wave, lane, H + (size_t)MP * FF, FF, WD2, FF, FF, Y + (size_t)MP * D, X1 + (size_t)MP * D, ALPHA, 0.5f, nullptr, nullptr);
        pg8::PlainSched S{H, WD2, 32, 8, FF, FF, G, bid};
        pg8::EpiResid E{Y, X1, ALPHA, 0.5f, false};
        pg8::gemm_phase<pg8::PlainSched, pg8::EpiResid, true, true>(lds, FF, FF, FF, S, E);
    }
    GRID_BAR();
    if (PHON(16)) for (int r = gw; r < MR; r += NGW) ln_row(Y + (size_t)r * D, P.in[I_LN3G], P.in[I_LN3B], out + O_Y + (size_t)r * D, nullptr, lane);
}

extern "C" void kernel_launch(void* const* d_in, const int* in_sizes, int n_in, void* d_out, int out_size, void* d_ws, size_t ws_size, hipStream_t stream) {
    static int grid = 0;
    if (grid == 0) {
        if (n_in != 35 || (size_t)out_size != O_END || ws_size < WS_END) { fprintf(stderr, "kernel_launch: unexpected shapes: n_in %d out %d (want %zu) ws %zu (need %zu)\n", n_in, out_size, (size_t)O_END, ws_size, (size_t)WS_END); grid = -1; return; }
        int dev = 0, cus = 0, per_cu = 0;
        hipGetDevice(&dev);
        hipDeviceGetAttribute(&cus, hipDeviceAttributeMultiprocessorCount, dev);
        hipFuncSetAttribute((const void*)fwd_kernel, hipFuncAttributeMaxDynamicSharedMemorySize, LDS_BYTES);
        hipOccupancyMaxActiveBlocksPerMultiprocessor(&per_cu, (const void*)fwd_kernel, NTHREADS, LDS_BYTES);
        if (per_cu < 1) { fprintf(stderr, "kernel_launch: occupancy query says %d blocks/CU\n", per_cu); per_cu = 1; }
        (void)hipGetLastError();
        grid = cus;
    }
    if (grid < 0) return;
    Params p{};
    for (int i = 0; i < 35; ++i) p.in[i] = (const float*)d_in[i];
    p.out = (float*)d_out; p.ws = (unsigned char*)d_ws;
    (void)hipMemsetAsync((char*)d_ws + WS_BAR, 0, (size_t)XCD_BAR_WORDS_ * 4, stream);
    void* args[] = {&p};
    hipError_t e = hipLaunchCooperativeKernel((const void*)fwd_kernel, dim3(grid), dim3(NTHREADS), args, LDS_BYTES, stream);
    if (e != hipSuccess) fprintf(stderr, "cooperative launch failed: %s (grid %d)\n", hipGetErrorString(e), grid);
}
```

Baseline: 1.948 ms.

## Fold LayerNorms into GEMM epilogues via row stats and gamma-folded weights

Removes the standalone LN1 and LN2 row passes and their two grid barriers. Residual epilogues now write fp32 and bf16 pre-norm outputs and atomically accumulate per-row sum and sum-of-squares. LN gamma is folded into the input-projection and FFN2 weights during transposition, together with per-column weight sums and beta terms. The following GEMM epilogues apply the mean/rstd correction, and the residual path normalizes on the fly. The cost is extra atomics, a wider workspace memset, and a single-pass variance whose cancellation and bf16 rounding of the pre-norm activations may reduce accuracy.

After: 1.940 ms. No clear change (-0.4%).

```diff
diff --git a/kernel.hip b/kernel.hip
--- a/kernel.hip
+++ b/kernel.hip
@@ -45,7 +45,9 @@
 constexpr size_t WS_KB = WS_MEMLN + al256((size_t)1024 * D * 2);
 constexpr size_t WS_VT = WS_KB + al256((size_t)1024 * 1024 * 2);
 constexpr size_t WS_BAR = WS_VT + al256((size_t)1024 * 1024 * 2);
-constexpr size_t WS_END = WS_BAR + al256((size_t)XCD_BAR_WORDS_ * 4);
+constexpr size_t WS_CS = WS_BAR + al256((size_t)XCD_BAR_WORDS_ * 4);
+constexpr size_t WS_RS = WS_CS + al256((size_t)2 * 2 * NZ * 4);
+constexpr size_t WS_END = WS_RS + al256((size_t)2 * MPAD * 2 * 4);
 
 constexpr size_t O_Y = 0;
 constexpr size_t O_MK = (size_t)MR * D;
@@ -70,6 +72,7 @@
 __device__ __forceinline__ float sigmoidf_(float x) { return __builtin_amdgcn_rcpf(1.0f + __expf(-x)); }
 __device__ __forceinline__ float siluf_(float x) { return x * sigmoidf_(x); }
 __device__ __forceinline__ float gelu_tanh(float x) { return x * sigmoidf_(1.5957691216057308f * (x + 0.044715f * x * x * x)); }
+__device__ __forceinline__ f32x2 ln_stats(f32x2 sm) { const float mu = sm[0] * (1.f / D); const float var = fmaxf(sm[1] * (1.f / D) - mu * mu, 0.f); return (f32x2){mu, 1.0f / sqrtf(var + LN_EPS)}; }
 __device__ __forceinline__ float wave_sum(float v) {
 #pragma unroll
     for (int o = 1; o < 64; o <<= 1) v += __shfl_xor(v, o);
@@ -246,16 +249,30 @@
 struct EpiSwiglu {
     static constexpr bool PERM = true, CAN_KEEP = false;
     bf16_t* H; int ldh;
+    const float* rsum; const float* cs;
     __device__ __forceinline__ void operator()(const f32x4 (&acc)[2][2][4][2], const Unit& u, int wr, int wc, int fr, int fq) const {
         const int row0 = u.pm * BM + wr * 64 + fr, col0 = u.pn * HALF + wc * 32 + 8 * fq;
+        f32x4 s1[2][2], s2[2][2];
+#pragma unroll
+        for (int bj = 0; bj < 2; ++bj)
+#pragma unroll
+            for (int n = 0; n < 2; ++n) { s1[bj][n] = (f32x4){0.f, 0.f, 0.f, 0.f}; s2[bj][n] = s1[bj][n];
+                if (rsum) { const int ci = u.pn * BM + bj * HALF + wc * 32 + 8 * fq + 4 * n; s1[bj][n] = *(const f32x4*)(cs + ci); s2[bj][n] = *(const f32x4*)(cs + NZ + ci); } }
 #pragma unroll
         for (int ai = 0; ai < 2; ++ai)
 #pragma unroll
             for (int m = 0; m < 4; ++m) {
-                bf16_t* rowp = H + (size_t)(row0 + ai * HALF + m * 16) * ldh + col0;
+                const int r = row0 + ai * HALF + m * 16;
+                bf16_t* rowp = H + (size_t)r * ldh + col0;
+                f32x2 st = (f32x2){0.f, 1.f};
+                if (rsum) st = ln_stats(*(const f32x2*)(rsum + 2 * (size_t)r));
                 f32x4 v0, v1;
 #pragma unroll
-                for (int j = 0; j < 4; ++j) { v0[j] = siluf_(acc[ai][0][m][0][j]) * acc[ai][1][m][0][j]; v1[j] = siluf_(acc[ai][0][m][1][j]) * acc[ai][1][m][1][j]; }
+                for (int j = 0; j < 4; ++j) {
+                    const float g0 = st[1] * (acc[ai][0][m][0][j] - st[0] * s1[0][0][j]) + s2[0][0][j], u0 = st[1] * (acc[ai][1][m][0][j] - st[0] * s1[1][0][j]) + s2[1][0][j];
+                    const float g1 = st[1] * (acc[ai][0][m][1][j] - st[0] * s1[0][1][j]) + s2[0][1][j], u1 = st[1] * (acc[ai][1][m][1][j] - st[0] * s1[1][1][j]) + s2[1][1][j];
+                    v0[j] = siluf_(g0) * u0; v1[j] = siluf_(g1) * u1;
+                }
                 u32x4 w; w.x = cvt_pk_bf16(v0[0], v0[1]); w.y = cvt_pk_bf16(v0[2], v0[3]); w.z = cvt_pk_bf16(v1[0], v1[1]); w.w = cvt_pk_bf16(v1[2], v1[3]);
                 *(u32x4*)rowp = w;
             }
@@ -263,32 +280,56 @@
 };
 struct EpiResid {
     static constexpr bool PERM = false, CAN_KEEP = false;
-    float* Y; const float* res; float alpha, scale; bool stream;
+    float* Y; const float* res; const float* rin; const float* lg; const float* lb; float alpha, scale; bf16_t* yb; float* rout; bool stream;
     __device__ __forceinline__ void operator()(const f32x4 (&acc)[2][2][4][2], const Unit& u, int wr, int wc, int fr, int fq) const {
         const int row0 = u.pm * BM + wr * 64 + fr, col0 = u.pn * BM + wc * 32 + 4 * fq;
+        f32x4 gg[2][2], bb[2][2];
+#pragma unroll
+        for (int bj = 0; bj < 2; ++bj)
+#pragma unroll
+            for (int n = 0; n < 2; ++n) { gg[bj][n] = (f32x4){1.f, 1.f, 1.f, 1.f}; bb[bj][n] = (f32x4){0.f, 0.f, 0.f, 0.f};
+                if (rin) { gg[bj][n] = *(const f32x4*)(lg + col0 + bj * HALF + n * 16); bb[bj][n] = *(const f32x4*)(lb + col0 + bj * HALF + n * 16); } }
 #pragma unroll
         for (int ai = 0; ai < 2; ++ai)
 #pragma unroll
             for (int m2 = 0; m2 < 2; ++m2) {
-                f32x4 xv[2][2][2];
-#pragma unroll
-                for (int mm = 0; mm < 2; ++mm)
+                f32x4 xv[2][2][2]; f32x2 st[2];
+#pragma unroll
+                for (int mm = 0; mm < 2; ++mm) {
+                    const int r = row0 + ai * HALF + (2 * m2 + mm) * 16;
+                    st[mm] = (f32x2){0.f, 1.f};
+                    if (rin) st[mm] = ln_stats(*(const f32x2*)(rin + 2 * (size_t)r));
 #pragma unroll
                     for (int bj = 0; bj < 2; ++bj)
 #pragma unroll
-                        for (int n = 0; n < 2; ++n) { const f32x4* rp = (const f32x4*)(res + (size_t)(row0 + ai * HALF + (2 * m2 + mm) * 16) * D + col0 + bj * HALF + n * 16); xv[mm][bj][n] = stream ? __builtin_nontemporal_load(rp) : *rp; }
-#pragma unroll
-                for (int mm = 0; mm < 2; ++mm)
+                        for (int n = 0; n < 2; ++n) { const f32x4* rp = (const f32x4*)(res + (size_t)r * D + col0 + bj * HALF + n * 16); xv[mm][bj][n] = stream ? __builtin_nontemporal_load(rp) : *rp; }
+                }
+#pragma unroll
+                for (int mm = 0; mm < 2; ++mm) {
+                    const int r = row0 + ai * HALF + (2 * m2 + mm) * 16;
+                    float ps = 0.f, pq = 0.f;
 #pragma unroll
                     for (int bj = 0; bj < 2; ++bj)
 #pragma unroll
-                        for (int n = 0; n < 2; ++n) *(f32x4*)(Y + (size_t)(row0 + ai * HALF + (2 * m2 + mm) * 16) * D + col0 + bj * HALF + n * 16) = xv[mm][bj][n] * alpha + acc[ai][bj][2 * m2 + mm][n] * scale;
+                        for (int n = 0; n < 2; ++n) {
+                            const f32x4 x = (xv[mm][bj][n] - st[mm][0]) * (gg[bj][n] * st[mm][1]) + bb[bj][n];
+                            const f32x4 o = x * alpha + acc[ai][bj][2 * m2 + mm][n] * scale;
+                            const size_t off = (size_t)r * D + col0 + bj * HALF + n * 16;
+                            *(f32x4*)(Y + off) = o;
+                            if (yb) { u32x2 w; w.x = cvt_pk_bf16(o[0], o[1]); w.y = cvt_pk_bf16(o[2], o[3]); *(u32x2*)(yb + off) = w; }
+                            ps += (o[0] + o[1]) + (o[2] + o[3]); pq += (o[0] * o[0] + o[1] * o[1]) + (o[2] * o[2] + o[3] * o[3]);
+                        }
+                    if (rout) {
+                        ps += __shfl_xor(ps, 16); pq += __shfl_xor(pq, 16); ps += __shfl_xor(ps, 32); pq += __shfl_xor(pq, 32);
+                        if (fq == 0) { atomicAdd(rout + 2 * (size_t)r, ps); atomicAdd(rout + 2 * (size_t)r + 1, pq); }
+                    }
+                }
             }
     }
 };
 struct EpiWin {
     static constexpr bool PERM = true, CAN_KEEP = false;
-    bf16_t* Z; const LAS float* gate_b; float* outK; float* outV; bf16_t* KB; bf16_t* VT;
+    bf16_t* Z; const LAS float* gate_b; float* outK; float* outV; bf16_t* KB; bf16_t* VT; const float* rsum; const float* cs;
     __device__ __forceinline__ void operator()(const f32x4 (&acc)[2][2][4][2], const Unit& u, int wr, int wc, int fr, int fq) const {
         const int row0 = u.pm * BM + wr * 64 + fr, col0 = u.pn * BM + wc * 32 + 8 * fq;
         if (u.kind == 0) {
@@ -298,14 +339,21 @@
             for (int bj = 0; bj < 2; ++bj)
 #pragma unroll
                 for (int n = 0; n < 2; ++n) gb[bj][n] = (mode == 2) ? *(const LAS f32x4*)(gate_b + (col0 - 5120) + bj * HALF + 4 * n) : (f32x4){0.f, 0.f, 0.f, 0.f};
+            f32x4 s1[2][2], s2[2][2];
+#pragma unroll
+            for (int bj = 0; bj < 2; ++bj)
+#pragma unroll
+                for (int n = 0; n < 2; ++n) { s1[bj][n] = *(const f32x4*)(cs + col0 + bj * HALF + 4 * n); s2[bj][n] = *(const f32x4*)(cs + NZ + col0 + bj * HALF + 4 * n); }
 #pragma unroll
             for (int ai = 0; ai < 2; ++ai)
 #pragma unroll
                 for (int m = 0; m < 4; ++m) {
-                    bf16_t* rowp = Z + (size_t)(row0 + ai * HALF + m * 16) * NZ + col0;
+                    const int r = row0 + ai * HALF + m * 16;
+                    bf16_t* rowp = Z + (size_t)r * NZ + col0;
+                    const f32x2 st = ln_stats(*(const f32x2*)(rsum + 2 * (size_t)r));
 #pragma unroll
                     for (int bj = 0; bj < 2; ++bj) {
-                        f32x4 v0 = acc[ai][bj][m][0], v1 = acc[ai][bj][m][1];
+                        f32x4 v0 = (acc[ai][bj][m][0] - s1[bj][0] * st[0]) * st[1] + s2[bj][0], v1 = (acc[ai][bj][m][1] - s1[bj][1] * st[0]) * st[1] + s2[bj][1];
                         if (mode == 1) {
 #pragma unroll
                             for (int j = 0; j < 4; ++j) { v0[j] = gelu_tanh(v0[j]); v1[j] = gelu_tanh(v1[j]); }
@@ -405,7 +453,7 @@
 #define PHON(n) (((PHMASK) >> (n)) & 1u)
 #define LDS_WAIT() asm volatile("s_waitcnt lgkmcnt(0)" ::: "memory")
 
-__device__ __forceinline__ void transpose_item(const float* W, int N, bf16_t* WT, int ldk, int k0, int n0, int dst_row0, LAS float* scr, int lane) {
+__device__ __forceinline__ void transpose_item(const float* W, int N, bf16_t* WT, int ldk, int k0, int n0, int dst_row0, LAS float* scr, int lane, const float* fg, const float* fb, float* cs) {
     f32x4 v[8];
     const int n4 = (lane & 7) * 4, kr = lane >> 3;
 #pragma unroll
@@ -414,10 +462,21 @@
     for (int i = 0; i < 8; ++i) { LAS float* d = scr + (kr + 8 * i) * 33 + n4; d[0] = v[i][0]; d[1] = v[i][1]; d[2] = v[i][2]; d[3] = v[i][3]; }
     LDS_WAIT(); asm volatile("" ::: "memory");
     const int c = lane & 7;
+    f32x4 g0 = (f32x4){1.f, 1.f, 1.f, 1.f}, g1 = g0, b0 = (f32x4){0.f, 0.f, 0.f, 0.f}, b1 = b0;
+    if (fg) { g0 = *(const f32x4*)(fg + k0 + 8 * c); g1 = *(const f32x4*)(fg + k0 + 8 * c + 4); b0 = *(const f32x4*)(fb + k0 + 8 * c); b1 = *(const f32x4*)(fb + k0 + 8 * c + 4); }
 #pragma unroll
     for (int j = 0; j < 4; ++j) { const int n = (lane >> 3) + 8 * j; const LAS float* s = scr + (8 * c) * 33 + n;
-        u32x4 o; o.x = cvt_pk_bf16(s[0 * 33], s[1 * 33]); o.y = cvt_pk_bf16(s[2 * 33], s[3 * 33]); o.z = cvt_pk_bf16(s[4 * 33], s[5 * 33]); o.w = cvt_pk_bf16(s[6 * 33], s[7 * 33]);
-        *(u32x4*)(WT + (size_t)(dst_row0 + n) * ldk + k0 + 8 * c) = o; }
+        const f32x4 w0 = (f32x4){s[0 * 33], s[1 * 33], s[2 * 33], s[3 * 33]}, w1 = (f32x4){s[4 * 33], s[5 * 33], s[6 * 33], s[7 * 33]};
+        const f32x4 f0 = w0 * g0, f1 = w1 * g1;
+        u32x4 o; o.x = cvt_pk_bf16(f0[0], f0[1]); o.y = cvt_pk_bf16(f0[2], f0[3]); o.z = cvt_pk_bf16(f1[0], f1[1]); o.w = cvt_pk_bf16(f1[2], f1[3]);
+        *(u32x4*)(WT + (size_t)(dst_row0 + n) * ldk + k0 + 8 * c) = o;
+        if (fg) {
+            float p1 = ((bflo(o.x) + bfhi(o.x)) + (bflo(o.y) + bfhi(o.y))) + ((bflo(o.z) + bfhi(o.z)) + (bflo(o.w) + bfhi(o.w)));
+            const f32x4 t0 = w0 * b0, t1 = w1 * b1;
+            float p2 = ((t0[0] + t0[1]) + (t0[2] + t0[3])) + ((t1[0] + t1[1]) + (t1[2] + t1[3]));
+            p1 += __shfl_xor(p1, 1); p2 += __shfl_xor(p2, 1); p1 += __shfl_xor(p1, 2); p2 += __shfl_xor(p2, 2); p1 += __shfl_xor(p1, 4); p2 += __shfl_xor(p2, 4);
+            if (c == 0) { atomicAdd(cs + dst_row0 + n, p1); atomicAdd(cs + NZ + dst_row0 + n, p2); }
+        } }
     LDS_WAIT(); asm volatile("" ::: "memory");
 }
 __device__ __forceinline__ void ln_row(const float* yrow, const float* g, const float* b, float* of, bf16_t* ob, int lane) {
@@ -500,7 +559,8 @@
 
 template <int MODE>
 __device__ __forceinline__ void skinny(LAS unsigned char* lds, int bid, int G, int wave, int lane, const bf16_t* A, int lda, const bf16_t* Bt, int ldb, int K,
-                                       float* Ys, const float* res, float alpha, float scale, const bf16_t* Zs, bf16_t* MBs) {
+                                       float* Ys, const float* res, float alpha, float scale, const bf16_t* Zs, bf16_t* MBs,
+                                       const float* rin, const float* lg, const float* lb, bf16_t* ybs, float* rout) {
     const int fr = lane & 15, fq = lane >> 4, tw = wave & 3, kh = wave >> 2;
     LAS f32x4* red = (LAS f32x4*)lds;
     for (int T0 = bid * 4; T0 < 1024; T0 += G * 4) {
@@ -536,7 +596,17 @@
         if (kh == 0) {
             tot += red[tw * 64 + lane];
             const size_t off = (size_t)(rt * 16 + fr) * D + ct * 16 + 4 * fq;
-            if (MODE == 0) { const f32x4 xv = *(const f32x4*)(res + off); *(f32x4*)(Ys + off) = xv * alpha + tot * scale; }
+            if (MODE == 0) {
+                f32x4 xv = *(const f32x4*)(res + off);
+                if (rin) { const f32x2 st = ln_stats(*(const f32x2*)(rin + 2 * (rt * 16 + fr))); const int cc = ct * 16 + 4 * fq;
+                    xv = (xv - st[0]) * (*(const f32x4*)(lg + cc) * st[1]) + *(const f32x4*)(lb + cc); }
+                const f32x4 o = xv * alpha + tot * scale;
+                *(f32x4*)(Ys + off) = o;
+                if (ybs) { u32x2 w; w.x = cvt_pk_bf16(o[0], o[1]); w.y = cvt_pk_bf16(o[2], o[3]); *(u32x2*)(ybs + off) = w; }
+                if (rout) { float ps = (o[0] + o[1]) + (o[2] + o[3]), pq = (o[0] * o[0] + o[1] * o[1]) + (o[2] * o[2] + o[3] * o[3]);
+                    ps += __shfl_xor(ps, 16); pq += __shfl_xor(pq, 16); ps += __shfl_xor(ps, 32); pq += __shfl_xor(pq, 32);
+                    if (fq == 0) { atomicAdd(rout + 2 * (rt * 16 + fr), ps); atomicAdd(rout + 2 * (rt * 16 + fr) + 1, pq); } }
+            }
             else { u32x2 w; w.x = cvt_pk_bf16(tot[0], tot[1]); w.y = cvt_pk_bf16(tot[2], tot[3]); *(u32x2*)(MBs + off) = w; }
         }
         __syncthreads();
@@ -558,6 +628,9 @@
 #define H ((bf16_t*)(P.ws + WS_ZH))
 #define Y ((float*)(P.ws + WS_Y))
 #define X1 ((float*)(P.ws + WS_X1))
+#define CSUM ((float*)(P.ws + WS_CS))
+#define YB2 ((bf16_t*)(P.ws + WS_X1))
+#define RSUM ((float*)(P.ws + WS_RS))
 #define VP ((bf16_t*)(P.ws + WS_VP))
 #define HL ((float*)(P.ws + WS_HL))
 #define AC ((float*)(P.ws + WS_AC))
@@ -645,12 +718,12 @@
         constexpr int IT_GU = (D / 64) * (NZ / 32), IT_DN = (FF / 64) * (D / 32), IT_SQ = (D / 64) * (D / 32), IT_BR = (BW / 64) * (D / 32), IT_LR = 2 * 4;
         constexpr int IT_TOTAL = 3 * IT_GU + 2 * IT_DN + 2 * IT_SQ + 3 * IT_BR + 16 * IT_LR;
         for (int it = gw; it < IT_TOTAL; it += NGW) {
-            int r = it; const float* W; bf16_t* WT; int N, ldk, mode = 0;
-            if (r < IT_GU) { W = P.in[I_WIN]; WT = WIN; N = NZ; ldk = D; }
+            int r = it; const float* W; bf16_t* WT; int N, ldk, mode = 0; const float* fg = nullptr; const float* fb = nullptr; float* cs = nullptr;
+            if (r < IT_GU) { W = P.in[I_WIN]; WT = WIN; N = NZ; ldk = D; fg = P.in[I_LN1G]; fb = P.in[I_LN1B]; cs = CSUM; }
             else if ((r -= IT_GU) < IT_SQ) { W = P.in[I_WKV]; WT = WKV; N = D; ldk = D; }
             else if ((r -= IT_SQ) < 3 * IT_BR) { const int k = r / IT_BR; r -= k * IT_BR; W = P.in[I_WBR] + (size_t)k * BW * D; WT = WBR + (size_t)k * D * BW; N = D; ldk = BW; }
             else if ((r -= 3 * IT_BR) < IT_SQ) { W = P.in[I_WOUT]; WT = WOUT; N = D; ldk = D; }
-            else if ((r -= IT_SQ) < IT_GU) { W = P.in[I_GU2]; WT = WGU2; N = NZ; ldk = D; mode = 1; }
+            else if ((r -= IT_SQ) < IT_GU) { W = P.in[I_GU2]; WT = WGU2; N = NZ; ldk = D; mode = 1; fg = P.in[I_LN2G]; fb = P.in[I_LN2B]; cs = CSUM + 2 * NZ; }
             else if ((r -= IT_GU) < IT_DN) { W = P.in[I_DN2]; WT = WD2; N = D; ldk = FF; }
             else if ((r -= IT_DN) < 16 * IT_LR) { const int m = r / IT_LR; r -= m * IT_LR; const int k = m >> 1, x = m & 1;
                 W = (x ? P.in[I_LWX] : P.in[I_LWA]) + (size_t)k * 128 * 128; WT = WLRU + (size_t)k * 256 * 128 + x * 128 * 128; N = 128; ldk = 128; }
@@ -659,7 +732,7 @@
             const int nblk = N / 32, kb = r / nblk, nb = r % nblk, n0 = 32 * nb;
             int dr = n0;
             if (mode == 1) dr = (n0 < FF) ? (n0 / 128) * 256 + (n0 % 128) : ((n0 - FF) / 128) * 256 + 128 + ((n0 - FF) % 128);
-            transpose_item(W, N, WT, ldk, 64 * kb, n0, dr, scr, lane);
+            transpose_item(W, N, WT, ldk, 64 * kb, n0, dr, scr, lane, fg, fb, cs);
         }
         for (int i = gw * 64 + lane; i < 4 * 128 * 128; i += NGW * 64) { const int t = (i >> 7) & 127, s = i & 127; const float w = P.in[I_WS][i]; WSP[i] = (bf16_t)(cvt_pk_bf16(s <= t ? w : 0.f, 0.f) & 0xffffu); }
         for (size_t i = (size_t)gw * 64 + lane; i < (size_t)MPAD * D / 8; i += (size_t)NGW * 64) {
@@ -677,18 +750,16 @@
 
     if (PHON(1)) {
         pg8::PlainSched S{XB, WGU1, 33, 44, D, D, G, bid};
-        pg8::EpiSwiglu E{H, FF};
+        pg8::EpiSwiglu E{H, FF, nullptr, nullptr};
         pg8::gemm_phase<pg8::PlainSched, pg8::EpiSwiglu, true, true>(lds, D, D, D, S, E);
     }
     GRID_BAR();
     if (PHON(2)) {
-        skinny<0>(lds, bid, G, wave, lane, H + (size_t)MP * FF, FF, WD1, FF, FF, Y + (size_t)MP * D, P.in[I_XS], ALPHA, 0.5f, nullptr, nullptr);
+        skinny<0>(lds, bid, G, wave, lane, H + (size_t)MP * FF, FF, WD1, FF, FF, Y + (size_t)MP * D, P.in[I_XS], ALPHA, 0.5f, nullptr, nullptr, nullptr, nullptr, nullptr, XB + (size_t)MP * D, RSUM + 2 * (size_t)MP);
         pg8::PlainSched S{H, WD1, 32, 8, FF, FF, G, bid};
-        pg8::EpiResid E{Y, P.in[I_XP], ALPHA, 0.5f, true};
+        pg8::EpiResid E{Y, P.in[I_XP], nullptr, nullptr, nullptr, ALPHA, 0.5f, XB, RSUM, true};
         pg8::gemm_phase<pg8::PlainSched, pg8::EpiResid, true, true>(lds, FF, FF, FF, S, E);
     }
-    GRID_BAR();
-    if (PHON(3)) for (int r = gw; r < MR; r += NGW) ln_row(Y + (size_t)r * D, P.in[I_LN1G], P.in[I_LN1B], X1 + (size_t)r * D, XB + (size_t)r * D, lane);
     GRID_BAR();
 
     if (PHON(4)) {
@@ -696,7 +767,7 @@
         for (int i = tid; i < 3 * D / 4; i += NTHREADS) *(LAS f32x4*)(gbl + 4 * i) = *(const f32x4*)(P.in[I_GATEB] + 4 * i);
         __syncthreads();
         pg8::WinSched S{XB, WIN, MEMLN, WKV, G, bid};
-        pg8::EpiWin E{Z, gbl, out + O_MK, out + O_MV, KB, VT};
+        pg8::EpiWin E{Z, gbl, out + O_MK, out + O_MV, KB, VT, RSUM, CSUM};
         pg8::gemm_phase<pg8::WinSched, pg8::EpiWin, true, true>(lds, D, D, D, S, E);
     }
     GRID_BAR();
@@ -1014,31 +1085,29 @@
     GRID_BAR();
 
     if (PHON(11)) {
-        skinny<1>(lds, bid, G, wave, lane, YS + (size_t)MP * 3 * BW, 3 * BW, WBR, BW, BW, nullptr, nullptr, 0.f, 0.f, Z + (size_t)MP * NZ, XB + (size_t)MP * D);
+        skinny<1>(lds, bid, G, wave, lane, YS + (size_t)MP * 3 * BW, 3 * BW, WBR, BW, BW, nullptr, nullptr, 0.f, 0.f, Z + (size_t)MP * NZ, XB + (size_t)MP * D, nullptr, nullptr, nullptr, nullptr, nullptr);
         pg8::BranchSched S{YS, WBR, G, bid};
         pg8::EpiMerge E{Z, XB};
         pg8::gemm_phase<pg8::BranchSched, pg8::EpiMerge, true, true>(lds, BW, 3 * BW, BW, S, E);
     }
     GRID_BAR();
     if (PHON(12)) {
-        skinny<0>(lds, bid, G, wave, lane, XB + (size_t)MP * D, D, WOUT, D, D, Y + (size_t)MP * D, X1 + (size_t)MP * D, ALPHA, 1.0f, nullptr, nullptr);
+        skinny<0>(lds, bid, G, wave, lane, XB + (size_t)MP * D, D, WOUT, D, D, Y + (size_t)MP * D, Y + (size_t)MP * D, ALPHA, 1.0f, nullptr, nullptr, RSUM + 2 * (size_t)MP, P.in[I_LN1G], P.in[I_LN1B], YB2 + (size_t)MP * D, RSUM + 2 * (size_t)(MPAD + MP));
         pg8::PlainSched S{XB, WOUT, 32, 8, D, D, G, bid};
-        pg8::EpiResid E{Y, X1, ALPHA, 1.0f, false};
+        pg8::EpiResid E{Y, Y, RSUM, P.in[I_LN1G], P.in[I_LN1B], ALPHA, 1.0f, YB2, RSUM + 2 * (size_t)MPAD, false};
         pg8::gemm_phase<pg8::PlainSched, pg8::EpiResid, true, true>(lds, D, D, D, S, E);
     }
-    GRID_BAR();
-    if (PHON(13)) for (int r = gw; r < MR; r += NGW) ln_row(Y + (size_t)r * D, P.in[I_LN2G], P.in[I_LN2B], X1 + (size_t)r * D, XB + (size_t)r * D, lane);
     GRID_BAR();
     if (PHON(14)) {
-        pg8::PlainSched S{XB, WGU2, 33, 44, D, D, G, bid};
-        pg8::EpiSwiglu E{H, FF};
+        pg8::PlainSched S{YB2, WGU2, 33, 44, D, D, G, bid};
+        pg8::EpiSwiglu E{H, FF, RSUM + 2 * (size_t)MPAD, CSUM + 2 * NZ};
         pg8::gemm_phase<pg8::PlainSched, pg8::EpiSwiglu, true, true>(lds, D, D, D, S, E);
     }
     GRID_BAR();
     if (PHON(15)) {
-        skinny<0>(lds, bid, G, wave, lane, H + (size_t)MP * FF, FF, WD2, FF, FF, Y + (size_t)MP * D, X1 + (size_t)MP * D, ALPHA, 0.5f, nullptr, nullptr);
+        skinny<0>(lds, bid, G, wave, lane, H + (size_t)MP * FF, FF, WD2, FF, FF, Y + (size_t)MP * D, Y + (size_t)MP * D, ALPHA, 0.5f, nullptr, nullptr, RSUM + 2 * (size_t)(MPAD + MP), P.in[I_LN2G], P.in[I_LN2B], nullptr, nullptr);
         pg8::PlainSched S{H, WD2, 32, 8, FF, FF, G, bid};
-        pg8::EpiResid E{Y, X1, ALPHA, 0.5f, false};
+        pg8::EpiResid E{Y, Y, RSUM + 2 * (size_t)MPAD, P.in[I_LN2G], P.in[I_LN2B], ALPHA, 0.5f, nullptr, nullptr, false};
         pg8::gemm_phase<pg8::PlainSched, pg8::EpiResid, true, true>(lds, FF, FF, FF, S, E);
     }
     GRID_BAR();
@@ -1062,7 +1131,7 @@
     Params p{};
     for (int i = 0; i < 35; ++i) p.in[i] = (const float*)d_in[i];
     p.out = (float*)d_out; p.ws = (unsigned char*)d_ws;
-    (void)hipMemsetAsync((char*)d_ws + WS_BAR, 0, (size_t)XCD_BAR_WORDS_ * 4, stream);
+    (void)hipMemsetAsync((char*)d_ws + WS_BAR, 0, WS_END - WS_BAR, stream);
     void* args[] = {&p};
     hipError_t e = hipLaunchCooperativeKernel((const void*)fwd_kernel, dim3(grid), dim3(NTHREADS), args, LDS_BYTES, stream);
     if (e != hipSuccess) fprintf(stderr, "cooperative launch failed: %s (grid %d)\n", hipGetErrorString(e), grid);
```
